# Optimization experiments

Measured on AMD Instinct MI355X. Metric: run time of the kernel, lower is better.

Reference implementation:

```python
"""Hybrid bidirectional encoder trunk: DEPTH post-norm (DeepNorm) layers.

Each layer:
  x <- LN1(alpha*x + 0.5*SwiGLU_1(x))                  (macaron half-step FFN)
  x <- LN2(alpha*x + W_o [DiffAttn(x) ; SWA_sink(x)])   (parallel head groups)
  x <- LN3(alpha*x + 0.5*SwiGLU_2(x))                  (macaron half-step FFN)
The mixer uses ONE combined input projection whose columns are split into the
differential-attention head group and the windowed GQA (with sink logits) head
group; both groups use rotary positions; outputs are concatenated over head
groups and passed through ONE output projection.

Inputs: x (BATCH, SEQ, D_MODEL) float32, positions (BATCH, SEQ) int32, weights.
Output: (BATCH, SEQ, D_MODEL).
"""
import math
import jax, jax.numpy as jnp
from jax import lax

D_MODEL = 1024
BATCH = 16
SEQ = 4096
DEPTH = 4

HEAD_DIM = 64
MIX_WIDTH = D_MODEL
DIFF_WIDTH = MIX_WIDTH // 2
DIFF_HEADS = DIFF_WIDTH // (2 * HEAD_DIM)
SWA_WIDTH = MIX_WIDTH - DIFF_WIDTH
SWA_Q_HEADS = SWA_WIDTH // HEAD_DIM
SWA_KV_HEADS = 2
SWA_GROUP = SWA_Q_HEADS // SWA_KV_HEADS
WINDOW = 128
BLOCK = 128
D_FF = ((8 * D_MODEL // 3 + 127) // 128) * 128
ROPE_THETA = 10000.0
ALPHA = (2.0 * DEPTH) ** 0.25
BETA = (8.0 * DEPTH) ** -0.25
LN_EPS = 1e-5
RMS_EPS = 1e-5

DQ = DIFF_HEADS * 2 * HEAD_DIM
DK = DIFF_HEADS * 2 * HEAD_DIM
DV = DIFF_HEADS * 2 * HEAD_DIM
SQ = SWA_Q_HEADS * HEAD_DIM
SK = SWA_KV_HEADS * HEAD_DIM
SV = SWA_KV_HEADS * HEAD_DIM
IN_COLS = DQ + DK + DV + SQ + SK + SV


def layer_norm(x, g, b):
    xf = x.astype(jnp.float32)
    mu = jnp.mean(xf, axis=-1, keepdims=True)
    var = jnp.mean(jnp.square(xf - mu), axis=-1, keepdims=True)
    y = (xf - mu) * lax.rsqrt(var + LN_EPS) * g.astype(jnp.float32) + b.astype(jnp.float32)
    return y.astype(x.dtype)


def swiglu(x, w_in, w_out):
    h = x @ w_in
    gate, up = h[..., :D_FF], h[..., D_FF:]
    return (jax.nn.silu(gate) * up) @ w_out


def rope_tables(positions):
    inv = jnp.power(ROPE_THETA, -jnp.arange(0, HEAD_DIM, 2, dtype=jnp.float32) / HEAD_DIM)
    ang = positions.astype(jnp.float32)[..., None] * inv
    ang = jnp.concatenate([ang, ang], axis=-1)[:, :, None, :]
    return jnp.cos(ang), jnp.sin(ang)


def apply_rope(t, cos, sin):
    half = HEAD_DIM // 2
    t1, t2 = t[..., :half], t[..., half:]
    rot = jnp.concatenate([-t2, t1], axis=-1)
    return (t * cos.astype(t.dtype) + rot * sin.astype(t.dtype)).astype(t.dtype)


def diff_attention(q, k, v, lam, subln_g, lambda_init):
    """Bidirectional differential attention, swept over 128-query blocks.
    q, k: (B,S,H,2,Dh) (rotary applied); v: (B,S,H,2Dh); lam: scalar."""
    B, S = q.shape[0], q.shape[1]
    nb = S // BLOCK
    scale = HEAD_DIM ** -0.5
    qb = q.reshape(B, nb, BLOCK, DIFF_HEADS, 2, HEAD_DIM).transpose(1, 0, 2, 3, 4, 5)

    def one_block(q_blk):
        s = jnp.einsum('bqhcd,bkhcd->bhcqk', q_blk, k).astype(jnp.float32) * scale
        p = jax.nn.softmax(s, axis=-1)
        a = p[:, :, 0] - lam * p[:, :, 1]
        return jnp.einsum('bhqk,bkhe->bqhe', a.astype(v.dtype), v)

    o = lax.map(one_block, qb)
    o = o.transpose(1, 0, 2, 3, 4).reshape(B, S, DIFF_HEADS, 2 * HEAD_DIM)
    of = o.astype(jnp.float32)
    of = of * lax.rsqrt(jnp.mean(jnp.square(of), axis=-1, keepdims=True) + RMS_EPS)
    of = of * subln_g.astype(jnp.float32) * (1.0 - lambda_init)
    return of.astype(v.dtype).reshape(B, S, DIFF_WIDTH)


def band_mask(S):
    nb = S // BLOCK
    qpos = jnp.arange(nb)[:, None, None] * BLOCK + jnp.arange(BLOCK)[None, :, None]
    kpos = (jnp.arange(nb)[:, None, None] - 1) * BLOCK + jnp.arange(3 * BLOCK)[None, None, :]
    return (jnp.abs(qpos - kpos) <= WINDOW) & (kpos >= 0) & (kpos < S)


def swa_sink_attention(q, k, v, sink, mask):
    """Centred sliding-window GQA (|i-j| <= WINDOW) with a per-head sink logit,
    computed in banded blocks. q: (B,S,Hq,Dh); k, v: (B,S,Hkv,Dh); sink: (Hq,)."""
    B, S = q.shape[0], q.shape[1]
    nb = S // BLOCK
    scale = HEAD_DIM ** -0.5
    qb = q.reshape(B, nb, BLOCK, SWA_KV_HEADS, SWA_GROUP, HEAD_DIM)

    def band(t):
        tp = jnp.pad(t, ((0, 0), (BLOCK, BLOCK), (0, 0), (0, 0)))
        tp = tp.reshape(B, nb + 2, BLOCK, SWA_KV_HEADS, HEAD_DIM)
        return jnp.concatenate([tp[:, :-2], tp[:, 1:-1], tp[:, 2:]], axis=2)

    kb, vb = band(k), band(v)
    s = jnp.einsum('bnqhgd,bnkhd->bnhgqk', qb, kb).astype(jnp.float32) * scale
    s = jnp.where(mask[None, :, None, None, :, :], s, -jnp.inf)
    sk = sink.astype(jnp.float32).reshape(1, 1, SWA_KV_HEADS, SWA_GROUP, 1, 1)
    m = jnp.maximum(jnp.max(s, axis=-1, keepdims=True), sk)
    e = jnp.exp(s - m)
    p = e / (jnp.sum(e, axis=-1, keepdims=True) + jnp.exp(sk - m))
    o = jnp.einsum('bnhgqk,bnkhd->bnqhgd', p.astype(v.dtype), vb)
    return o.reshape(B, S, SWA_WIDTH)


def hybrid_mixer(x, cos, sin, mask, w_in, w_out, lam_vec, subln_g, sink, lambda_init):
    B, S = x.shape[0], x.shape[1]
    h = x @ w_in
    o0 = 0
    dq = h[..., o0:o0 + DQ]; o0 += DQ
    dk = h[..., o0:o0 + DK]; o0 += DK
    dv = h[..., o0:o0 + DV]; o0 += DV
    sq = h[..., o0:o0 + SQ]; o0 += SQ
    sk = h[..., o0:o0 + SK]; o0 += SK
    sv = h[..., o0:o0 + SV]

    dq = apply_rope(dq.reshape(B, S, 2 * DIFF_HEADS, HEAD_DIM), cos, sin)
    dk = apply_rope(dk.reshape(B, S, 2 * DIFF_HEADS, HEAD_DIM), cos, sin)
    dq = dq.reshape(B, S, DIFF_HEADS, 2, HEAD_DIM)
    dk = dk.reshape(B, S, DIFF_HEADS, 2, HEAD_DIM)
    dv = dv.reshape(B, S, DIFF_HEADS, 2 * HEAD_DIM)
    lv = lam_vec.astype(jnp.float32)
    lam = jnp.exp(jnp.sum(lv[0] * lv[1])) - jnp.exp(jnp.sum(lv[2] * lv[3])) + lambda_init
    y_diff = diff_attention(dq, dk, dv, lam, subln_g, lambda_init)

    sq = apply_rope(sq.reshape(B, S, SWA_Q_HEADS, HEAD_DIM), cos, sin)
    sk = apply_rope(sk.reshape(B, S, SWA_KV_HEADS, HEAD_DIM), cos, sin)
    sv = sv.reshape(B, S, SWA_KV_HEADS, HEAD_DIM)
    y_swa = swa_sink_attention(sq, sk, sv, sink, mask)

    return jnp.concatenate([y_diff, y_swa], axis=-1) @ w_out


def setup_inputs(seed: int = 0) -> dict:
    key = jax.random.key(seed)
    ks = jax.random.split(key, 14)
    f32 = jnp.float32
    x = jax.random.normal(ks[0], (BATCH, SEQ, D_MODEL), f32)
    positions = jnp.broadcast_to(jnp.arange(SEQ, dtype=jnp.int32)[None, :], (BATCH, SEQ))
    col_scale = jnp.concatenate([
        jnp.ones((DQ + DK,), f32), jnp.full((DV,), BETA, f32),
        jnp.ones((SQ + SK,), f32), jnp.full((SV,), BETA, f32)])
    w_in = jax.random.normal(ks[1], (DEPTH, D_MODEL, IN_COLS), f32) * (D_MODEL ** -0.5) * col_scale
    w_out = jax.random.normal(ks[2], (DEPTH, MIX_WIDTH, D_MODEL), f32) * (MIX_WIDTH ** -0.5) * BETA
    diff_lambda = jax.random.normal(ks[3], (DEPTH, 4, HEAD_DIM), f32) * 0.1
    diff_subln_g = 1.0 + 0.02 * jax.random.normal(ks[4], (DEPTH, 2 * HEAD_DIM), f32)
    swa_sink = 0.5 * jax.random.normal(ks[5], (DEPTH, SWA_Q_HEADS), f32)
    ffn1_w_in = jax.random.normal(ks[6], (DEPTH, D_MODEL, 2 * D_FF), f32) * (D_MODEL ** -0.5)
    ffn1_w_out = jax.random.normal(ks[7], (DEPTH, D_FF, D_MODEL), f32) * (D_FF ** -0.5) * BETA
    ffn2_w_in = jax.random.normal(ks[8], (DEPTH, D_MODEL, 2 * D_FF), f32) * (D_MODEL ** -0.5)
    ffn2_w_out = jax.random.normal(ks[9], (DEPTH, D_FF, D_MODEL), f32) * (D_FF ** -0.5) * BETA
    ln_g = 1.0 + 0.02 * jax.random.normal(ks[10], (DEPTH, 3, D_MODEL), f32)
    ln_b = 0.02 * jax.random.normal(ks[11], (DEPTH, 3, D_MODEL), f32)
    return {"x": x, "positions": positions, "w_in": w_in, "w_out": w_out,
            "diff_lambda": diff_lambda, "diff_subln_g": diff_subln_g, "swa_sink": swa_sink,
            "ffn1_w_in": ffn1_w_in, "ffn1_w_out": ffn1_w_out,
            "ffn2_w_in": ffn2_w_in, "ffn2_w_out": ffn2_w_out,
            "ln_g": ln_g, "ln_b": ln_b}


def reference(x, positions, w_in, w_out, diff_lambda, diff_subln_g, swa_sink,
              ffn1_w_in, ffn1_w_out, ffn2_w_in, ffn2_w_out, ln_g, ln_b):
    S = x.shape[1]
    cos, sin = rope_tables(positions)
    mask = band_mask(S)
    for l in range(DEPTH):
        lambda_init = 0.8 - 0.6 * math.exp(-0.3 * l)
        x = layer_norm(ALPHA * x + 0.5 * swiglu(x, ffn1_w_in[l], ffn1_w_out[l]), ln_g[l, 0], ln_b[l, 0])
        mix = hybrid_mixer(x, cos, sin, mask, w_in[l], w_out[l], diff_lambda[l],
                           diff_subln_g[l], swa_sink[l], lambda_init)
        x = layer_norm(ALPHA * x + mix, ln_g[l, 1], ln_b[l, 1])
        x = layer_norm(ALPHA * x + 0.5 * swiglu(x, ffn2_w_in[l], ffn2_w_out[l]), ln_g[l, 2], ln_b[l, 2])
    return x
```

## Files before the change

### kernel.hip

```cpp
#include <hip/hip_runtime.h>
#include <hip/hip_cooperative_groups.h>
#include <cstdio>
#include <cstdint>
#include <cmath>
namespace cg = cooperative_groups;
namespace pg8 {
#define PG8_LAS __attribute__((address_space(3)))
typedef unsigned short bf16_t;
typedef short bf16x8 __attribute__((ext_vector_type(8)));
typedef float f32x4 __attribute__((ext_vector_type(4)));
typedef unsigned u32x4 __attribute__((ext_vector_type(4)));
constexpr int BM = 256, BK = 64, HALF = 128, HTB = HALF * BK * 2  , STAGE_BYTES = 8 * HTB, NXCD = 8, WGM = 8;

__host__ __device__ __forceinline__ int lds_byte(int r, int c) { const int st = (r >> 4) * 2 + (c >> 5), rr = r & 15, cc = c & 31, ob = rr * 64 + cc * 2; return st * 1024 + (ob ^ (((ob >> 9) & 1) << 5)); }
__host__ __device__ __forceinline__ void stage_rc(int b, int& R, int& C) { const int st = b / 1024, sb = b % 1024, swz = sb ^ (((sb >> 9) & 1) << 5); R = (st >> 1) * 16 + swz / 64; C = (st & 1) * 32 + (swz % 64) / 2; }
__host__ __device__ __forceinline__ int perm32(int rho) { const int n = rho >> 4, i = rho & 15; return 8 * (i >> 2) + 4 * n + (i & 3); }

struct Unit { int pm, pn; };
struct Gemm { const bf16_t* A; const bf16_t* Bt; int M, N, K; };

struct StaticOrder {
    int nM, nN, nwg, G, c;
    __host__ __device__ void init(int M, int N, int G_, int c_) { nM = M / BM; nN = N / BM; nwg = nM * nN; G = G_; c = c_; }
    __host__ __device__ bool next(int i, Unit& u) const {
        const long L = (long)i * G + c; if (L >= nwg) return false;
        int wgid = (int)L; { const int q = nwg / NXCD, r = nwg % NXCD, xcd = wgid % NXCD, off = wgid / NXCD; wgid = (xcd < r ? xcd * (q + 1) : r * (q + 1) + (xcd - r) * q) + off; }
        const int nig = WGM * nN, gid = wgid / nig, fm = gid * WGM, gsz = (nM - fm) < WGM ? (nM - fm) : WGM;
        u.pm = fm + ((wgid % nig) % gsz); u.pn = (wgid % nig) / gsz; return true;
    }
    __device__ __forceinline__ void a_ready(const Unit&) const {}
    __device__ __forceinline__ void done(const Unit&) const {}
};

typedef float f32x2_t __attribute__((ext_vector_type(2))); typedef __bf16 bf16x2_t __attribute__((ext_vector_type(2)));
__device__ __forceinline__ unsigned cvtpk(float lo, float hi) { f32x2_t v = {lo, hi}; bf16x2_t b = __builtin_convertvector(v, bf16x2_t); return __builtin_bit_cast(unsigned, b); }
typedef _Float16 f16x8 __attribute__((ext_vector_type(8))); typedef _Float16 f16x2_t __attribute__((ext_vector_type(2)));
template <bool F16> __device__ __forceinline__ f32x4 mma16(bf16x8 a, bf16x8 b, f32x4 c) {
    if constexpr (F16) return __builtin_amdgcn_mfma_f32_16x16x32_f16(__builtin_bit_cast(f16x8, a), __builtin_bit_cast(f16x8, b), c, 0, 0, 0);
    else return __builtin_amdgcn_mfma_f32_16x16x32_bf16(a, b, c, 0, 0, 0);
}
__device__ __forceinline__ unsigned cvtpk_h(float lo, float hi) { f16x2_t v = {(_Float16)lo, (_Float16)hi}; return __builtin_bit_cast(unsigned, v); }
__device__ __forceinline__ float silu_f(float g) { return g * __builtin_amdgcn_rcpf(1.0f + __builtin_amdgcn_exp2f(-1.4426950408889634f * g)); }

typedef float f32x2v __attribute__((ext_vector_type(2)));
struct RowLN {
    const float* st; const float* cs; const float* bw;
    __device__ __forceinline__ void row(int r, float& a, float& c) const {
        if (st) { const f32x2v s = *(const f32x2v*)(st + 2 * (size_t)r); const float mu = s.x * (1.0f / 1024.0f), var = s.y * (1.0f / 1024.0f) - mu * mu; a = rsqrtf(var + 1e-5f); c = -a * mu; }
        else { a = 1.0f; c = 0.0f; }
    }
};
struct EpiSwiGLU {
    static constexpr bool PERM = true, AFTER_DRAIN = false, F16 = true;
    bf16_t* H; int ldh; RowLN ln;
    __device__ __forceinline__ void operator()(const f32x4 (&acc)[2][2][4][2], const Unit& u, int wr, int wc, int fr, int fq) const {
        const int row0 = u.pm * BM + wr * 64 + fr, col0 = u.pn * HALF + wc * 32 + 8 * fq, wrow0 = u.pn * BM + wc * 32 + 8 * fq;
        f32x4 cs[2][2], bw[2][2];
#pragma unroll
        for (int bj = 0; bj < 2; ++bj)
#pragma unroll
            for (int n = 0; n < 2; ++n) { const f32x4 z = (f32x4){0.f, 0.f, 0.f, 0.f}; cs[bj][n] = ln.st ? *(const f32x4*)(ln.cs + wrow0 + bj * HALF + 4 * n) : z; bw[bj][n] = ln.st ? *(const f32x4*)(ln.bw + wrow0 + bj * HALF + 4 * n) : z; }
#pragma unroll
        for (int ai = 0; ai < 2; ++ai)
#pragma unroll
            for (int m = 0; m < 4; ++m) {
                const int row = row0 + ai * HALF + m * 16; float a, c; ln.row(row, a, c);
                const f32x4 g0 = acc[ai][0][m][0] * a + cs[0][0] * c + bw[0][0], g1 = acc[ai][0][m][1] * a + cs[0][1] * c + bw[0][1];
                const f32x4 u0 = acc[ai][1][m][0] * a + cs[1][0] * c + bw[1][0], u1 = acc[ai][1][m][1] * a + cs[1][1] * c + bw[1][1];
                u32x4 w;
                w.x = cvtpk(silu_f(g0[0]) * u0[0], silu_f(g0[1]) * u0[1]); w.y = cvtpk(silu_f(g0[2]) * u0[2], silu_f(g0[3]) * u0[3]);
                w.z = cvtpk(silu_f(g1[0]) * u1[0], silu_f(g1[1]) * u1[1]); w.w = cvtpk(silu_f(g1[2]) * u1[2], silu_f(g1[3]) * u1[3]);
                *(u32x4*)(H + (size_t)row * ldh + col0) = w;
            }
    }
};
struct EpiRes {
    static constexpr bool PERM = true, AFTER_DRAIN = false, F16 = false;
    const float* x0; bf16_t* yh; const float* st; const float* g; const float* b; float* st_new; float alpha, s;
    __device__ __forceinline__ void operator()(const f32x4 (&acc)[2][2][4][2], const Unit& u, int wr, int wc, int fr, int fq) const {
        const int row0 = u.pm * BM + wr * 64 + fr, col0 = u.pn * BM + wc * 32 + 8 * fq;
        f32x4 gv[2][2], bv[2][2];
#pragma unroll
        for (int bj = 0; bj < 2; ++bj)
#pragma unroll
            for (int n = 0; n < 2; ++n) { gv[bj][n] = st ? *(const f32x4*)(g + col0 + bj * HALF + 4 * n) : (f32x4){1.f, 1.f, 1.f, 1.f}; bv[bj][n] = st ? *(const f32x4*)(b + col0 + bj * HALF + 4 * n) : (f32x4){0.f, 0.f, 0.f, 0.f}; }
#pragma unroll
        for (int ai = 0; ai < 2; ++ai)
#pragma unroll
            for (int m = 0; m < 4; ++m) {
                const int row = row0 + ai * HALF + m * 16; const size_t off = (size_t)row * 1024 + col0;
                float a = 1.0f, mu = 0.0f;
                if (st) { const f32x2v sv = *(const f32x2v*)(st + 2 * (size_t)row); mu = sv.x * (1.0f / 1024.0f); a = rsqrtf(sv.y * (1.0f / 1024.0f) - mu * mu + 1e-5f); }
                float s1 = 0.f, s2 = 0.f;
#pragma unroll
                for (int bj = 0; bj < 2; ++bj) {
                    f32x4 yp[2];
                    if (st) { const f16x8 hv = *(const f16x8*)(yh + off + bj * HALF);
                        yp[0] = (f32x4){(float)hv[0], (float)hv[1], (float)hv[2], (float)hv[3]}; yp[1] = (f32x4){(float)hv[4], (float)hv[5], (float)hv[6], (float)hv[7]}; }
                    else { yp[0] = *(const f32x4*)(x0 + off + bj * HALF); yp[1] = *(const f32x4*)(x0 + off + bj * HALF + 4); }
                    f32x4 y[2];
#pragma unroll
                    for (int n = 0; n < 2; ++n) { const f32x4 x = (yp[n] - mu) * a * gv[bj][n] + bv[bj][n];
                        y[n] = x * alpha + acc[ai][bj][m][n] * s;
                        s1 += (y[n][0] + y[n][1]) + (y[n][2] + y[n][3]); s2 += (y[n][0] * y[n][0] + y[n][1] * y[n][1]) + (y[n][2] * y[n][2] + y[n][3] * y[n][3]); }
                    u32x4 w; w.x = cvtpk_h(y[0][0], y[0][1]); w.y = cvtpk_h(y[0][2], y[0][3]); w.z = cvtpk_h(y[1][0], y[1][1]); w.w = cvtpk_h(y[1][2], y[1][3]);
                    *(u32x4*)(yh + off + bj * HALF) = w;
                }
                s1 += __shfl_xor(s1, 16); s1 += __shfl_xor(s1, 32); s2 += __shfl_xor(s2, 16); s2 += __shfl_xor(s2, 32);
                if (fq == 0) { atomicAdd(st_new + 2 * (size_t)row, s1); atomicAdd(st_new + 2 * (size_t)row + 1, s2); }
                if (m == 3) asm volatile("" ::: "memory");
            }
    }
};
struct EpiQKV {
    static constexpr bool PERM = true, AFTER_DRAIN = false, F16 = true;
    bf16_t* O; const float* rope; float qscale; RowLN ln;
    __device__ __forceinline__ void operator()(const f32x4 (&acc)[2][2][4][2], const Unit& u, int wr, int wc, int fr, int fq) const {
        const int pn = u.pn, row0 = u.pm * BM + wr * 64 + fr, col0 = pn * BM + wc * 32 + 8 * fq, i0 = 16 * (wc & 1) + 4 * fq;
        const bool anyrope = (pn != 4 && pn != 5);
        const float sc = (pn < 2 || pn == 6 || pn == 7) ? qscale : 1.0f;
        f32x4 cs[2][2], bw[2][2];
#pragma unroll
        for (int bj = 0; bj < 2; ++bj)
#pragma unroll
            for (int n = 0; n < 2; ++n) { cs[bj][n] = *(const f32x4*)(ln.cs + col0 + bj * HALF + 4 * n); bw[bj][n] = *(const f32x4*)(ln.bw + col0 + bj * HALF + 4 * n); }
#pragma unroll
        for (int ai = 0; ai < 2; ++ai)
#pragma unroll
            for (int m = 0; m < 4; ++m) {
                const int row = row0 + ai * HALF + m * 16; float a, c; ln.row(row, a, c);
                f32x4 cs4 = (f32x4){1.f, 1.f, 1.f, 1.f}, sn = (f32x4){0.f, 0.f, 0.f, 0.f};
                if (anyrope) { cs4 = *(const f32x4*)(rope + (size_t)row * 64 + i0); sn = *(const f32x4*)(rope + (size_t)row * 64 + 32 + i0); }
#pragma unroll
                for (int bj = 0; bj < 2; ++bj) {
                    const bool rp = anyrope && !(pn == 8 && bj == 1);
                    f32x4 v0 = acc[ai][bj][m][0] * a + cs[bj][0] * c + bw[bj][0], v1 = acc[ai][bj][m][1] * a + cs[bj][1] * c + bw[bj][1];
                    if (rp) {
                        const f32x4 a0 = v0, a1 = v1;
                        v0[0] = a0[0] * cs4[0] - a0[1] * sn[0]; v0[1] = a0[1] * cs4[0] + a0[0] * sn[0];
                        v0[2] = a0[2] * cs4[1] - a0[3] * sn[1]; v0[3] = a0[3] * cs4[1] + a0[2] * sn[1];
                        v1[0] = a1[0] * cs4[2] - a1[1] * sn[2]; v1[1] = a1[1] * cs4[2] + a1[0] * sn[2];
                        v1[2] = a1[2] * cs4[3] - a1[3] * sn[3]; v1[3] = a1[3] * cs4[3] + a1[2] * sn[3];
                    }
                    v0 = v0 * sc; v1 = v1 * sc;
                    u32x4 w; w.x = cvtpk(v0[0], v0[1]); w.y = cvtpk(v0[2], v0[3]); w.z = cvtpk(v1[0], v1[1]); w.w = cvtpk(v1[2], v1[3]);
                    *(u32x4*)(O + (size_t)row * 2304 + col0 + bj * HALF) = w;
                }
            }
    }
};

template <class Epi, class Sched, bool ALIGN_EPI = false, bool SP2 = false>
__device__ __forceinline__ void gemm_phase(PG8_LAS unsigned char* lds, const Gemm g, const Sched& S, const Epi& E) {
    int tid_ = threadIdx.x; asm volatile("" : "+v"(tid_));
    const int tid = tid_, wid = __builtin_amdgcn_readfirstlane(tid >> 6), lane = tid & 63, wr = wid >> 2, wc = wid & 3, fr = lane & 15, fq = lane >> 4;
    const int K = g.K, nt = K / BK;
    unsigned voffA[2], voffB[2];
#pragma unroll
    for (int i = 0; i < 2; ++i) { int R, C; stage_rc(tid * 16 + i * 8192, R, C); const int Rb = Epi::PERM ? ((R & ~31) + perm32(R & 31)) : R;
        voffA[i] = (unsigned)(R * K + C) * 2u; voffB[i] = (unsigned)(Rb * K + C) * 2u; }
    const size_t kstep = (size_t)(BK * 2);
    const size_t hstep = (size_t)HALF * K * 2;
    const size_t tstep = 2 * hstep;
    const unsigned ldsw = (unsigned)wid * 1024u;
    const int aoff = lds_byte(wr * 64 + fr, fq * 8), boff = lds_byte(wc * 32 + fr, fq * 8);
#define PG8_SA(b, h) (((b) * 2 + (h)) * HTB)
#define PG8_SB(b, h) ((4 + (b) * 2 + (h)) * HTB)
#define PG8_STAGE(bufoff, gbase, voff) do { _Pragma("unroll") for (int _i = 0; _i < 2; ++_i) \
        __builtin_amdgcn_global_load_lds((const unsigned*)((const char*)(gbase) + (voff)[_i]), (PG8_LAS unsigned*)(lds + (bufoff) + ldsw + _i * 8192), 16, 0, 0); } while (0)
#define PG8_LDA(dst, b, h) do { _Pragma("unroll") for (int m = 0; m < 4; ++m) _Pragma("unroll") for (int k = 0; k < 2; ++k) dst[m][k] = *(const PG8_LAS bf16x8*)(lds + PG8_SA(b, h) + aoff + m * 2048 + k * 1024); } while (0)
#define PG8_LDB(dst, b, h) do { _Pragma("unroll") for (int n = 0; n < 2; ++n) _Pragma("unroll") for (int k = 0; k < 2; ++k) dst[n][k] = *(const PG8_LAS bf16x8*)(lds + PG8_SB(b, h) + boff + n * 2048 + k * 1024); } while (0)
#define PG8_MMA(ai, bj, At, Bt) do { __builtin_amdgcn_s_setprio(1); _Pragma("unroll") for (int m = 0; m < 4; ++m) _Pragma("unroll") for (int n = 0; n < 2; ++n) _Pragma("unroll") for (int k = 0; k < 2; ++k) \
        acc[ai][bj][m][n] = mma16<Epi::F16>(Bt[n][k], At[m][k], acc[ai][bj][m][n]); __builtin_amdgcn_s_setprio(0); } while (0)
#define PG8_WAIT_V(n) asm volatile("s_waitcnt vmcnt(" #n ")" ::: "memory")
#define PG8_WAIT_L(n) asm volatile("s_waitcnt lgkmcnt(" #n ")" ::: "memory")
#define PG8_BAR __builtin_amdgcn_s_barrier()
#define PG8_SCHED __builtin_amdgcn_sched_barrier(0)
    Unit cur, nxt; int ui = 0;
    if (!S.next(0, cur)) return;
    f32x4 acc[2][2][4][2];
#pragma unroll
    for (int a = 0; a < 2; ++a)
#pragma unroll
        for (int b = 0; b < 2; ++b)
#pragma unroll
            for (int m = 0; m < 4; ++m)
#pragma unroll
                for (int n = 0; n < 2; ++n) acc[a][b][m][n] = (f32x4){0.f, 0.f, 0.f, 0.f};
    bf16x8 At[4][2], B0[2][2], B1[2][2];
    const char* cA = (const char*)g.A + (size_t)cur.pm * tstep; const char* cB = (const char*)g.Bt + (size_t)cur.pn * tstep;
    S.a_ready(cur);
    if constexpr (SP2) {
        PG8_STAGE(PG8_SB(0, 0), cB, voffB); PG8_STAGE(PG8_SB(0, 1), cB + hstep, voffB); PG8_STAGE(PG8_SA(0, 0), cA, voffA); PG8_STAGE(PG8_SA(0, 1), cA + hstep, voffA);
        if (wr == 1) PG8_BAR;
        PG8_WAIT_V(2); PG8_BAR;
        PG8_STAGE(PG8_SB(1, 0), cB + kstep, voffB); PG8_STAGE(PG8_SA(1, 0), cA + kstep, voffA); PG8_STAGE(PG8_SB(1, 1), cB + hstep + kstep, voffB);
        PG8_WAIT_V(6); PG8_BAR;
    } else {
        PG8_STAGE(PG8_SB(0, 0), cB, voffB); PG8_STAGE(PG8_SA(0, 0), cA, voffA); PG8_STAGE(PG8_SB(0, 1), cB + hstep, voffB); PG8_STAGE(PG8_SA(0, 1), cA + hstep, voffA);
        if (wr == 1) PG8_BAR;
        PG8_WAIT_V(4); PG8_BAR;
        PG8_STAGE(PG8_SB(1, 0), cB + kstep, voffB); PG8_STAGE(PG8_SA(1, 0), cA + kstep, voffA); PG8_STAGE(PG8_SB(1, 1), cB + hstep + kstep, voffB);
        PG8_WAIT_V(6); PG8_BAR;
    }
    for (;;) {
        const bool has_next = S.next(ui + 1, nxt);
        const char* nA = has_next ? (const char*)g.A + (size_t)nxt.pm * tstep : cA; const char* nB = has_next ? (const char*)g.Bt + (size_t)nxt.pn * tstep : cB;
        for (int t = 0; t < nt; t += 2) {
            const bool last = (t == nt - 2);
            const char* a1 = cA + (size_t)(t + 1) * kstep;
            const char* a2 = last ? nA : cA + (size_t)(t + 2) * kstep; const char* b2 = last ? nB : cB + (size_t)(t + 2) * kstep;
            const char* a3 = a2 + kstep; const char* b3 = b2 + kstep;
            if (last && has_next) S.a_ready(nxt);
            if constexpr (SP2) {
            PG8_LDB(B0, 0, 0); PG8_LDB(B1, 0, 1); PG8_SCHED; PG8_LDA(At, 0, 0); PG8_STAGE(PG8_SA(1, 1), a1 + hstep, voffA);
            PG8_WAIT_V(8); PG8_WAIT_L(0); PG8_BAR; PG8_MMA(0, 0, At, B0); PG8_MMA(0, 1, At, B1); PG8_BAR; PG8_SCHED;
            PG8_LDA(At, 0, 1); PG8_STAGE(PG8_SB(0, 0), b2, voffB); PG8_STAGE(PG8_SB(0, 1), b2 + hstep, voffB); PG8_STAGE(PG8_SA(0, 0), a2, voffA);
            PG8_WAIT_V(8); PG8_WAIT_L(0); PG8_BAR; PG8_MMA(1, 0, At, B0); PG8_MMA(1, 1, At, B1); PG8_BAR; PG8_SCHED;
            PG8_LDB(B0, 1, 0); PG8_LDB(B1, 1, 1); PG8_SCHED; PG8_LDA(At, 1, 0); PG8_STAGE(PG8_SA(0, 1), a2 + hstep, voffA);
            PG8_WAIT_V(8); PG8_WAIT_L(0); PG8_BAR; PG8_MMA(0, 0, At, B0); PG8_MMA(0, 1, At, B1); PG8_BAR; PG8_SCHED;
            PG8_LDA(At, 1, 1); PG8_STAGE(PG8_SB(1, 0), b3, voffB); PG8_STAGE(PG8_SB(1, 1), b3 + hstep, voffB); PG8_STAGE(PG8_SA(1, 0), a3, voffA);
            PG8_WAIT_V(8); PG8_WAIT_L(0); PG8_BAR; PG8_MMA(1, 0, At, B0); PG8_MMA(1, 1, At, B1); PG8_BAR; PG8_SCHED;
            } else {
            PG8_LDB(B0, 0, 0); PG8_SCHED; PG8_LDA(At, 0, 0); PG8_STAGE(PG8_SA(1, 1), a1 + hstep, voffA);
            PG8_WAIT_L(8); PG8_BAR; PG8_WAIT_L(0); PG8_MMA(0, 0, At, B0); PG8_BAR; PG8_SCHED;
            PG8_LDB(B1, 0, 1); PG8_STAGE(PG8_SB(0, 0), b2, voffB);
            PG8_BAR; PG8_WAIT_L(0); PG8_MMA(0, 1, At, B1); PG8_BAR;
            PG8_LDA(At, 0, 1); PG8_STAGE(PG8_SA(0, 0), a2, voffA);
            PG8_BAR; PG8_WAIT_L(0); PG8_MMA(1, 0, At, B0); PG8_BAR; PG8_SCHED;
            PG8_STAGE(PG8_SB(0, 1), b2 + hstep, voffB);
            PG8_WAIT_V(6); PG8_BAR; PG8_MMA(1, 1, At, B1); PG8_BAR;
            PG8_LDB(B0, 1, 0); PG8_SCHED; PG8_LDA(At, 1, 0); PG8_STAGE(PG8_SA(0, 1), a2 + hstep, voffA);
            PG8_WAIT_L(8); PG8_BAR; PG8_WAIT_L(0); PG8_MMA(0, 0, At, B0); PG8_BAR; PG8_SCHED;
            PG8_LDB(B1, 1, 1); PG8_STAGE(PG8_SB(1, 0), b3, voffB);
            PG8_BAR; PG8_WAIT_L(0); PG8_MMA(0, 1, At, B1); PG8_BAR;
            PG8_LDA(At, 1, 1); PG8_STAGE(PG8_SA(1, 0), a3, voffA);
            PG8_BAR; PG8_WAIT_L(0); PG8_MMA(1, 0, At, B0); PG8_BAR; PG8_SCHED;
            PG8_STAGE(PG8_SB(1, 1), b3 + hstep, voffB);
            PG8_WAIT_V(6); PG8_BAR; PG8_MMA(1, 1, At, B1); PG8_BAR;
            }
        }
        if constexpr (ALIGN_EPI) { if (wr == 0) PG8_BAR; }
        if constexpr (!Epi::AFTER_DRAIN) { E(acc, cur, wr, wc, fr, fq); S.done(cur); }
        if (!has_next) break;
#pragma unroll
        for (int a = 0; a < 2; ++a)
#pragma unroll
            for (int b = 0; b < 2; ++b)
#pragma unroll
                for (int m = 0; m < 4; ++m)
#pragma unroll
                    for (int n = 0; n < 2; ++n) acc[a][b][m][n] = (f32x4){0.f, 0.f, 0.f, 0.f};
        cur = nxt; cA = nA; cB = nB; ++ui;
        if constexpr (ALIGN_EPI) { if (wr == 1) PG8_BAR; }
    }
    PG8_WAIT_V(0);
    if constexpr (!ALIGN_EPI) { if (wr == 0) PG8_BAR; }
    PG8_BAR;
    if constexpr (Epi::AFTER_DRAIN) { E.fused(acc, cur, wr, wc, fr, fq, lds, wid, lane); S.done(cur); }
#undef PG8_SA
#undef PG8_SB
#undef PG8_STAGE
#undef PG8_LDA
#undef PG8_LDB
#undef PG8_MMA
#undef PG8_WAIT_V
#undef PG8_WAIT_L
#undef PG8_BAR
#undef PG8_SCHED
}
}

namespace att {
using pg8::bf16_t; using pg8::bf16x8; using pg8::f32x4; using pg8::u32x4; using pg8::cvtpk;
#define ALDS __attribute__((address_space(3)))
typedef float f32x16 __attribute__((ext_vector_type(16)));
typedef short s16x4 __attribute__((ext_vector_type(4)));
typedef unsigned u32x2 __attribute__((ext_vector_type(2)));
constexpr int PITCH = 2304;
constexpr float THR = 8.0f;
__device__ __forceinline__ void glds16(const void* gsrc, unsigned lds_dst) { unsigned keep;
    asm volatile("s_mov_b32 %0, m0\n\ts_mov_b32 m0, %2\n\ts_nop 0\n\tglobal_load_lds_dwordx4 %1, off\n\ts_mov_b32 m0, %0" : "=&s"(keep) : "v"(gsrc), "s"(lds_dst) : "memory"); }
__device__ __forceinline__ unsigned rfl(unsigned v) { return (unsigned)__builtin_amdgcn_readfirstlane((int)v); }
__device__ __forceinline__ int pi23(int x) { return (x & ~12) | ((x & 4) << 1) | ((x & 8) >> 1); }
__device__ __forceinline__ s16x4 vtr(const ALDS unsigned char* p) { return __builtin_bit_cast(s16x4, __builtin_amdgcn_ds_read_tr16_b64_v4i16((ALDS s16x4*)p)); }
__device__ __forceinline__ float halfswap_max(float v) { auto rr = __builtin_amdgcn_permlane32_swap(__float_as_uint(v), __float_as_uint(v), false, false); return fmaxf(__uint_as_float(rr[0]), __uint_as_float(rr[1])); }
__device__ __forceinline__ float halfswap_sum(float v) { auto rr = __builtin_amdgcn_permlane32_swap(__float_as_uint(v), __float_as_uint(v), false, false); return __uint_as_float(rr[0]) + __uint_as_float(rr[1]); }

template <int DV, bool BAND>
__device__ __forceinline__ float attn_core(ALDS unsigned char* ring, const int wid, const int lane,
                                           const bf16_t* Qw, const bf16_t* ksrc, const bf16_t* vsrc, const int koff,
                                           const int t0, const int t1, const int tq, const int qpos, const float m_init, float l, f32x16 (&o)[DV / 32]) {
    constexpr int NDB = DV / 32, SLOT = (DV == 128) ? 32768 : 16384, VOFF = (DV == 128) ? 16384 : 8192, ROWB = DV * 2, NP = (DV == 128) ? 4 : 2;
    const int r32 = lane & 31, hi = lane >> 5;
    const unsigned ring_a = (unsigned)(uintptr_t)ring;
    bf16x8 qr[4];
#pragma unroll
    for (int d0 = 0; d0 < 4; ++d0) qr[d0] = *(const bf16x8*)(Qw + (size_t)r32 * PITCH + d0 * 16 + hi * 8);
#define ATT_ISSUE(t_, so_) do { const size_t go_ = (size_t)(t_) * (64 * PITCH); const unsigned d_ = ring_a + (unsigned)(so_) + (unsigned)wid * 1024u; \
        glds16(ksrc + go_, rfl(d_)); \
        if (DV == 128) { glds16(ksrc + go_ + 64, rfl(d_ + 8192u)); glds16(vsrc + go_, rfl(ring_a + (unsigned)(so_) + (unsigned)VOFF + (unsigned)wid * 2048u)); \
                         glds16(vsrc + go_ + 4 * PITCH, rfl(ring_a + (unsigned)(so_) + (unsigned)VOFF + (unsigned)wid * 2048u + 1024u)); } \
        else { glds16(vsrc + go_, rfl(d_ + (unsigned)VOFF)); } } while (0)
    ATT_ISSUE(t0, 0);
    { const int tn = (t0 + 1 < t1) ? t0 + 1 : t1 - 1; ATT_ISSUE(tn, SLOT); }
    const int g = (lane >> 4) & 1, q4 = (lane & 15) >> 2, p = lane & 3, sw = (DV == 128) ? q4 : (q4 >> 1);
    int va[NDB];
#pragma unroll
    for (int db = 0; db < NDB; ++db) va[db] = VOFF + (8 * hi + q4) * ROWB + ((db ^ sw) << 6) + (2 * g + (p >> 1)) * 16 + 8 * (p & 1);
    const int ka = koff + hi * 1024 + r32 * 16;
    float m = m_init;
    f32x16 negm;
#pragma unroll
    for (int r = 0; r < 16; ++r) negm[r] = -m;
#pragma unroll
    for (int db = 0; db < NDB; ++db)
#pragma unroll
        for (int r = 0; r < 16; ++r) o[db][r] = 0.f;
    if (wid >= 4) __builtin_amdgcn_s_setprio(1);
    int s_cur = 0, s_n2 = 2 * SLOT;
    for (int t = t0; t < t1; ++t) {
        asm volatile("s_waitcnt vmcnt(%0)" :: "n"(NP) : "memory");
        asm volatile("s_waitcnt lgkmcnt(0)\n\ts_barrier" ::: "memory");
        { const int tn = (t + 2 < t1) ? t + 2 : t1 - 1; ATT_ISSUE(tn, s_n2); }
        const ALDS unsigned char* sb = ring + s_cur;
        f32x16 p0 = negm, p1 = negm;
        bf16x8 kf[8];
#pragma unroll
        for (int d0 = 0; d0 < 4; ++d0) { kf[2 * d0] = *(const ALDS bf16x8*)(sb + ka + d0 * 2048); kf[2 * d0 + 1] = *(const ALDS bf16x8*)(sb + ka + d0 * 2048 + 512); }
        s16x4 vlo[2][NDB], vhh[2][NDB];
#pragma unroll
        for (int db = 0; db < NDB; ++db) { vlo[0][db] = vtr(sb + va[db]); vhh[0][db] = vtr(sb + va[db] + 4 * ROWB); }
        __builtin_amdgcn_sched_barrier(0);
#pragma unroll
        for (int d0 = 0; d0 < 4; ++d0) {
            p0 = __builtin_amdgcn_mfma_f32_32x32x16_bf16(kf[2 * d0], qr[d0], p0, 0, 0, 0);
            p1 = __builtin_amdgcn_mfma_f32_32x32x16_bf16(kf[2 * d0 + 1], qr[d0], p1, 0, 0, 0);
        }
        if (BAND) {
            if (t == tq - 2 || t == tq + 2) {
                const int rel0 = t * 64 + 8 * hi - qpos;
#pragma unroll
                for (int r = 0; r < 16; ++r) { const int rel = rel0 + 16 * (r >> 3) + (r & 7);
                    if (rel < -128 || rel > 128) p0[r] = -INFINITY;
                    if (rel + 32 < -128 || rel + 32 > 128) p1[r] = -INFINITY; }
            }
        }
        float mx = fmaxf(p0[0], p1[0]);
#pragma unroll
        for (int r = 1; r < 16; ++r) mx = fmaxf(fmaxf(mx, p0[r]), p1[r]);
        mx = halfswap_max(mx);
        const bool first = (!BAND) && (t == t0);
        const float dl = first ? mx : ((mx > THR) ? mx : 0.f);
        if (__any(dl != 0.f)) {
            m += dl;
#pragma unroll
            for (int r = 0; r < 16; ++r) { p0[r] -= dl; p1[r] -= dl; negm[r] = -m; }
            const float f = first ? 1.f : __builtin_amdgcn_exp2f(-dl);
            l *= f;
#pragma unroll
            for (int db = 0; db < NDB; ++db)
#pragma unroll
                for (int r = 0; r < 16; ++r) o[db][r] *= f;
        }
        float ssum = 0.f;
        bf16x8 pf;
#define ATT_EXP_SLICE(P_, B_, DST_) do { u32x4 w_; \
        P_[B_ + 0] = __builtin_amdgcn_exp2f(P_[B_ + 0]); P_[B_ + 1] = __builtin_amdgcn_exp2f(P_[B_ + 1]); P_[B_ + 2] = __builtin_amdgcn_exp2f(P_[B_ + 2]); P_[B_ + 3] = __builtin_amdgcn_exp2f(P_[B_ + 3]); \
        P_[B_ + 4] = __builtin_amdgcn_exp2f(P_[B_ + 4]); P_[B_ + 5] = __builtin_amdgcn_exp2f(P_[B_ + 5]); P_[B_ + 6] = __builtin_amdgcn_exp2f(P_[B_ + 6]); P_[B_ + 7] = __builtin_amdgcn_exp2f(P_[B_ + 7]); \
        ssum += ((P_[B_ + 0] + P_[B_ + 1]) + (P_[B_ + 2] + P_[B_ + 3])) + ((P_[B_ + 4] + P_[B_ + 5]) + (P_[B_ + 6] + P_[B_ + 7])); \
        w_.x = cvtpk(P_[B_ + 0], P_[B_ + 1]); w_.y = cvtpk(P_[B_ + 2], P_[B_ + 3]); w_.z = cvtpk(P_[B_ + 4], P_[B_ + 5]); w_.w = cvtpk(P_[B_ + 6], P_[B_ + 7]); DST_ = __builtin_bit_cast(bf16x8, w_); } while (0)
        ATT_EXP_SLICE(p0, 0, pf);
        __builtin_amdgcn_sched_barrier(0);
#pragma unroll
        for (int ks = 0; ks < 4; ++ks) {
            bf16x8 pfn = pf;
            if (ks + 1 < 4) {
#pragma unroll
                for (int db = 0; db < NDB; ++db) { vlo[(ks + 1) & 1][db] = vtr(sb + va[db] + (ks + 1) * (16 * ROWB)); vhh[(ks + 1) & 1][db] = vtr(sb + va[db] + (ks + 1) * (16 * ROWB) + 4 * ROWB); }
            }
#pragma unroll
            for (int db = 0; db < NDB; ++db) {
                const s16x4 lo = vlo[ks & 1][db], hh = vhh[ks & 1][db];
                const bf16x8 vf = (bf16x8){lo[0], lo[1], lo[2], lo[3], hh[0], hh[1], hh[2], hh[3]};
                o[db] = __builtin_amdgcn_mfma_f32_32x32x16_bf16(vf, pf, o[db], 0, 0, 0);
            }
            if (ks == 0) ATT_EXP_SLICE(p0, 8, pfn);
            if (ks == 1) ATT_EXP_SLICE(p1, 0, pfn);
            if (ks == 2) ATT_EXP_SLICE(p1, 8, pfn);
            if (ks + 1 < 4) {
                __builtin_amdgcn_sched_group_barrier(0x100, 2 * NDB, 0);
#pragma unroll
                for (int db = 0; db < NDB; ++db) { __builtin_amdgcn_sched_group_barrier(0x008, 1, 0); __builtin_amdgcn_sched_group_barrier(0x002, 20 / NDB, 0); }
            }
            __builtin_amdgcn_sched_barrier(0);
            pf = pfn;
        }
#undef ATT_EXP_SLICE
        l += ssum;
        s_cur = (s_cur == 2 * SLOT) ? 0 : s_cur + SLOT; s_n2 = (s_n2 == 2 * SLOT) ? 0 : s_n2 + SLOT;
    }
    __builtin_amdgcn_s_setprio(0);
    asm volatile("s_waitcnt vmcnt(0) lgkmcnt(0)\n\ts_barrier" ::: "memory");
#undef ATT_ISSUE
    return l;
}

__device__ __forceinline__ void diff_unit(ALDS unsigned char* ring, const int wid, int lane, const bf16_t* qkv, bf16_t* ymix, const int u, const float lam, const float post, const float* subg) {
    asm volatile("" : "+v"(lane));
    const int bh = u >> 5, qb = u & 31, b = bh >> 2, h = bh & 3, comp = wid >> 2, wq = wid & 3, r32 = lane & 31, hi = lane >> 5;
    const size_t rowbase = (size_t)b * 4096;
    const int q0 = qb * 128 + wq * 32;
    const bf16_t* Qw = qkv + (rowbase + q0) * PITCH + h * 128 + comp * 64;
    const bf16_t* ksrc = qkv + (rowbase + pi23(lane)) * PITCH + 512 + h * 128 + wid * 8;
    const bf16_t* vsrc = qkv + (rowbase + 8 * wid + (lane >> 4)) * PITCH + 1024 + h * 128 + (((lane & 15) ^ ((lane >> 4) << 2)) * 8);
    f32x16 o[4];
    float l = attn_core<128, false>(ring, wid, lane, Qw, ksrc, vsrc, comp * 8192, 0, 64, 0, 0, 0.f, 0.f, o);
    l = halfswap_sum(l);
    const float inv = 1.0f / l;
    ALDS f32x4* X = (ALDS f32x4*)ring + (size_t)wq * (16 * 64);
    if (comp == 1) {
#pragma unroll
        for (int db = 0; db < 4; ++db)
#pragma unroll
            for (int rq = 0; rq < 4; ++rq) X[(db * 4 + rq) * 64 + lane] = (f32x4){o[db][4 * rq] * inv, o[db][4 * rq + 1] * inv, o[db][4 * rq + 2] * inv, o[db][4 * rq + 3] * inv};
    }
    asm volatile("s_waitcnt lgkmcnt(0)\n\ts_barrier" ::: "memory");
    if (comp == 0) {
        float ss = 0.f;
#pragma unroll
        for (int db = 0; db < 4; ++db)
#pragma unroll
            for (int rq = 0; rq < 4; ++rq) { const f32x4 o2 = X[(db * 4 + rq) * 64 + lane];
#pragma unroll
                for (int e = 0; e < 4; ++e) { const float d = o[db][4 * rq + e] * inv - lam * o2[e]; o[db][4 * rq + e] = d; ss += d * d; } }
        ss = halfswap_sum(ss);
        const float rs = rsqrtf(ss * (1.0f / 128.0f) + 1e-5f) * post;
        bf16_t* orow = ymix + (rowbase + q0 + r32) * 1024 + h * 128 + 4 * hi;
#pragma unroll
        for (int db = 0; db < 4; ++db)
#pragma unroll
            for (int rq = 0; rq < 4; ++rq) { const f32x4 gv = *(const f32x4*)(subg + 32 * db + 8 * rq + 4 * hi);
                u32x2 w; w.x = cvtpk(o[db][4 * rq] * rs * gv[0], o[db][4 * rq + 1] * rs * gv[1]); w.y = cvtpk(o[db][4 * rq + 2] * rs * gv[2], o[db][4 * rq + 3] * rs * gv[3]);
                *(u32x2*)(orow + 32 * db + 8 * rq) = w; }
    }
    asm volatile("s_waitcnt lgkmcnt(0)\n\ts_barrier" ::: "memory");
}

__device__ __forceinline__ void swa_unit(ALDS unsigned char* ring, const int wid, int lane, const bf16_t* qkv, bf16_t* ymix, const int u, const float* sink) {
    asm volatile("" : "+v"(lane));
    const int bkv = u >> 6, qblk = u & 63, b = bkv >> 1, kvh = bkv & 1, head = kvh * 4 + (wid >> 1), r32 = lane & 31, hi = lane >> 5;
    const size_t rowbase = (size_t)b * 4096;
    const int q0 = qblk * 64 + (wid & 1) * 32;
    const bf16_t* Qw = qkv + (rowbase + q0) * PITCH + 1536 + head * 64;
    const bf16_t* ksrc = qkv + (rowbase + pi23(lane)) * PITCH + 2048 + kvh * 64 + wid * 8;
    const bf16_t* vsrc = qkv + (rowbase + 8 * wid + (lane >> 3)) * PITCH + 2176 + kvh * 64 + (((lane & 7) ^ (((lane >> 4) & 1) << 2)) * 8);
    const int t0 = (qblk - 2 > 0) ? qblk - 2 : 0, t1 = ((qblk + 2 < 63) ? qblk + 2 : 63) + 1;
    f32x16 o[2];
    float l = attn_core<64, true>(ring, wid, lane, Qw, ksrc, vsrc, 0, t0, t1, qblk, q0 + r32, sink[head] * 1.4426950408889634f, (hi == 0) ? 1.0f : 0.0f, o);
    l = halfswap_sum(l);
    const float inv = 1.0f / l;
    bf16_t* orow = ymix + (rowbase + q0 + r32) * 1024 + 512 + head * 64 + 4 * hi;
#pragma unroll
    for (int db = 0; db < 2; ++db)
#pragma unroll
        for (int rq = 0; rq < 4; ++rq) { u32x2 w; w.x = cvtpk(o[db][4 * rq] * inv, o[db][4 * rq + 1] * inv); w.y = cvtpk(o[db][4 * rq + 2] * inv, o[db][4 * rq + 3] * inv);
            *(u32x2*)(orow + 32 * db + 8 * rq) = w; }
}
}

#ifndef REP_ATT
#define REP_ATT 1
#endif
#ifndef REP_G1
#define REP_G1 1
#endif
#ifndef REP_SYNC
#define REP_SYNC 1
#endif
#ifndef REP_LN
#define REP_LN 1
#endif
#ifndef REP_PRO
#define REP_PRO 1
#endif
constexpr int NWAVES = 8;
constexpr int M = 65536, D = 1024, FF = 2816, NIN = 2304, SEQ = 4096, DEPTH = 4;
constexpr size_t MiB = 1u << 20;
constexpr size_t W1_OFF = 0, W1_B = (size_t)2 * FF * D * 2, W2_OFF = W1_OFF + W1_B, W2_B = (size_t)D * FF * 2, WIN_OFF = W2_OFF + W2_B, WIN_B = (size_t)NIN * D * 2,
                 WO_OFF = WIN_OFF + WIN_B, WO_B = (size_t)D * D * 2, W3_OFF = WO_OFF + WO_B, W4_OFF = W3_OFF + W1_B, WL_STRIDE = W4_OFF + W2_B;
constexpr size_t WS_W = 0, WS_ROPE = 160 * MiB, WS_XB = 176 * MiB, WS_H = 304 * MiB, WS_YM = 656 * MiB, WS_CSBW = 784 * MiB, WS_ST = 785 * MiB, WS_CTL = 786 * MiB, WS_END = 787 * MiB;
constexpr size_t CTL_ZERO_BYTES = 16384;
constexpr int CSBW_N = 2 * FF;
static_assert((size_t)DEPTH * 3 * 2 * CSBW_N * 4 <= MiB && (size_t)2 * M * 2 * 4 <= MiB, "aux map");
static_assert(WL_STRIDE * DEPTH <= WS_ROPE && WS_ROPE + (size_t)M * 64 * 4 <= WS_XB && WS_XB + (size_t)M * D * 2 <= WS_H && WS_H + (size_t)M * FF * 2 <= WS_YM && WS_YM + (size_t)M * D * 2 <= WS_END, "d_ws map");
constexpr int LDS_BYTES = 147456;
constexpr float ALPHA = 1.681792830507429f;
constexpr float QSCALE = 0.125f * 1.4426950408889634f;

typedef unsigned short bf16;
typedef float f32x4 __attribute__((ext_vector_type(4)));
typedef unsigned v4u __attribute__((ext_vector_type(4)));
typedef unsigned v2u __attribute__((ext_vector_type(2)));
using pg8::cvtpk;

struct Args { const float* in[13]; float* out; unsigned char* ws; float inv[32]; float lam_init[4]; };

__device__ __forceinline__ float wave_sum(float v) {
#pragma unroll
    for (int o = 1; o < 64; o <<= 1) v += __shfl_xor(v, o);
    return v;
}
__device__ __forceinline__ int src_col(int type, int n) {
    if (type == 1) { const int pn = n >> 8, w = n & 255; return (w < 128) ? (128 * pn + w) : (FF + 128 * pn + (w - 128)); }
    if (type == 2) { const bool rp = (n < 1024) || (n >= 1536 && n < 2176); return rp ? ((n & ~63) + ((n & 63) >> 1) + 32 * (n & 1)) : n; }
    return n;
}
template <bool F16> __device__ __forceinline__ void transpose_item(const float* W, int K, int N, int type, const float* gk, bf16* WT, ALDS float* scr, int item, int lane) {
    const int nblk = N / 32, kb = item / nblk, nb = item % nblk, k0 = 64 * kb, n0 = 32 * nb;
    const int sc = src_col(type, n0 + (lane & 31));
#pragma unroll 8
    for (int i = 0; i < 32; ++i) { const int kk = 2 * i + (lane >> 5); scr[kk * 33 + (lane & 31)] = W[(size_t)(k0 + kk) * N + sc] * (gk ? gk[k0 + kk] : 1.0f); }
    asm volatile("s_waitcnt lgkmcnt(0)" ::: "memory");
    const int c = lane & 7;
#pragma unroll
    for (int j = 0; j < 4; ++j) { const int n = (lane >> 3) + 8 * j; const ALDS float* s = scr + (8 * c) * 33 + n;
        v4u o; if (F16) { o.x = pg8::cvtpk_h(s[0 * 33], s[1 * 33]); o.y = pg8::cvtpk_h(s[2 * 33], s[3 * 33]); o.z = pg8::cvtpk_h(s[4 * 33], s[5 * 33]); o.w = pg8::cvtpk_h(s[6 * 33], s[7 * 33]); }
        else { o.x = cvtpk(s[0 * 33], s[1 * 33]); o.y = cvtpk(s[2 * 33], s[3 * 33]); o.z = cvtpk(s[4 * 33], s[5 * 33]); o.w = cvtpk(s[6 * 33], s[7 * 33]); }
        *(v4u*)(WT + (size_t)(n0 + n) * K + k0 + 8 * c) = o; }
    asm volatile("s_waitcnt lgkmcnt(0)" ::: "memory");
}
__device__ __forceinline__ void sincos_f32angle(float ang, float& c, float& s) {
    const double a = (double)ang, k = __builtin_rint(a * 0.63661977236758134308);
    double r = __builtin_fma(-k, 1.57079632679489655800e+00, a); r = __builtin_fma(-k, 6.12323399573676603587e-17, r);
    const double r2 = r * r;
    double sp = -1.0 / 1307674368000.0; sp = sp * r2 + 1.0 / 6227020800.0; sp = sp * r2 - 1.0 / 39916800.0; sp = sp * r2 + 1.0 / 362880.0; sp = sp * r2 - 1.0 / 5040.0; sp = sp * r2 + 1.0 / 120.0; sp = sp * r2 - 1.0 / 6.0;
    const double sn = r + r * r2 * sp;
    double cp = 1.0 / 20922789888000.0; cp = cp * r2 - 1.0 / 87178291200.0; cp = cp * r2 + 1.0 / 479001600.0; cp = cp * r2 - 1.0 / 3628800.0; cp = cp * r2 + 1.0 / 40320.0; cp = cp * r2 - 1.0 / 720.0; cp = cp * r2 + 1.0 / 24.0; cp = cp * r2 - 0.5;
    const double cn = 1.0 + r2 * cp;
    const int q = ((int)k) & 3;
    const double cc = (q == 0) ? cn : (q == 1) ? -sn : (q == 2) ? -cn : sn;
    const double ss = (q == 0) ? sn : (q == 1) ? cn : (q == 2) ? -sn : -cn;
    c = (float)cc; s = (float)ss;
}
__device__ __forceinline__ void ln_row(const float* xrow, const float* g, const float* bta, float* orow, bf16* brow, int lane) {
    asm volatile("" : "+v"(lane));
    const f32x4* xr = (const f32x4*)xrow + lane;
    f32x4 v[4]; float s = 0.f;
#pragma unroll
    for (int j = 0; j < 4; ++j) { v[j] = xr[64 * j]; s += (v[j][0] + v[j][1]) + (v[j][2] + v[j][3]); }
    const float mean = wave_sum(s) * (1.f / D); float s2 = 0.f;
#pragma unroll
    for (int j = 0; j < 4; ++j) { v[j] = v[j] - mean; s2 += (v[j][0] * v[j][0] + v[j][1] * v[j][1]) + (v[j][2] * v[j][2] + v[j][3] * v[j][3]); }
    const float rstd = 1.0f / sqrtf(wave_sum(s2) * (1.f / D) + 1e-5f);
#pragma unroll
    for (int j = 0; j < 4; ++j) { const f32x4 gg = *((const f32x4*)g + lane + 64 * j), bb = *((const f32x4*)bta + lane + 64 * j);
        const f32x4 y = v[j] * rstd * gg + bb;
        *((f32x4*)orow + lane + 64 * j) = y;
        v2u w; w.x = cvtpk(y[0], y[1]); w.y = cvtpk(y[2], y[3]); *((v2u*)brow + lane + 64 * j) = w; }
}

#define XB_TMO      128
#define XB_XCNT(j)  (256  + 64 * (j))
#define XB_XSUB(j)  (1280 + 64 * (j))
#define XB_XGEN(j)  (2304 + 64 * (j))
#define XB_TOP      3328
#define XB_TOPGEN   3392
#define XCD_BAR_WORDS 3456
#define XB_SPIN_CAP (1u << 18)

__device__ __forceinline__ unsigned xb_ld(unsigned* p)              { return __hip_atomic_load(p, __ATOMIC_RELAXED, __HIP_MEMORY_SCOPE_AGENT); }
__device__ __forceinline__ unsigned xb_add(unsigned* p, unsigned v) { return __hip_atomic_fetch_add(p, v, __ATOMIC_RELAXED, __HIP_MEMORY_SCOPE_AGENT); }
__device__ __forceinline__ unsigned xb_xcc_id() { return (unsigned)__builtin_amdgcn_s_getreg((3 << 11) | 20) & 0xFu; }
#define XB_SPIN(cond, bar) do { unsigned _sp = 0; while (cond) { __builtin_amdgcn_s_sleep(1); \
    if ((++_sp & 255u) == 0u) { if (xb_ld(&(bar)[XB_TMO])) break; if (_sp > XB_SPIN_CAP) { atomicAdd(&(bar)[XB_TMO], 1u); break; } } } } while (0)

struct XcdBarrier {
    unsigned* bar; unsigned x;
    volatile ALDS unsigned* st;
};

__device__ __forceinline__ XcdBarrier xcd_barrier_post(unsigned* bar, volatile ALDS unsigned* st) {
    XcdBarrier b; b.bar = bar; b.x = xb_xcc_id(); b.st = st;
    if (threadIdx.x == 0) (void)xb_add(&bar[XB_XCNT(b.x)], 1u);
    return b;
}
__device__ __forceinline__ void xcd_barrier_complete(unsigned* bar, unsigned x, unsigned& nloc, unsigned& nx) {
    const unsigned G = gridDim.x * gridDim.y * gridDim.z;
    unsigned sum, cnt, mine, sp = 0u;
    for (;;) {
        sum = 0u; cnt = 0u; mine = 0u;
#pragma unroll
        for (unsigned j = 0; j < 16; ++j) { const unsigned c = xb_ld(&bar[XB_XCNT(j)]); sum += c; cnt += (c > 0u) ? 1u : 0u; mine = (j == x) ? c : mine; }
        if (sum == G) break;
        __builtin_amdgcn_s_sleep(1);
        if ((++sp & 255u) == 0u) { if (xb_ld(&bar[XB_TMO])) break; if (sp > XB_SPIN_CAP) { atomicAdd(&bar[XB_TMO], 1u); break; } }
    }
    nloc = mine > 0u ? mine : 1u; nx = cnt > 0u ? cnt : 1u;
}

__device__ __forceinline__ void xcd_barrier(const XcdBarrier& b) {
    asm volatile("s_waitcnt vmcnt(0)" ::: "memory");
    __syncthreads();
    if (threadIdx.x == 0) {
        unsigned* bar = b.bar;
        __builtin_amdgcn_s_waitcnt(0);
        unsigned nloc = b.st[0], nx = b.st[1];
        if (nloc == 0u) { xcd_barrier_complete(bar, b.x, nloc, nx); b.st[0] = nloc; b.st[1] = nx; }
        const unsigned old = xb_add(&bar[XB_XSUB(b.x)], 1u);
        const unsigned gen = old / nloc;
        if (old + 1u == (gen + 1u) * nloc) {
            __builtin_amdgcn_fence(__ATOMIC_RELEASE, "agent");
            asm volatile("s_waitcnt vmcnt(0)" ::: "memory");
            const unsigned og = xb_add(&bar[XB_TOP], 1u);
            const unsigned tg = og / nx;
            if (og + 1u == (tg + 1u) * nx) xb_add(&bar[XB_TOPGEN], 1u);
            else XB_SPIN(xb_ld(&bar[XB_TOPGEN]) == tg, bar);
            __builtin_amdgcn_fence(__ATOMIC_ACQUIRE, "agent");
            xb_add(&bar[XB_XGEN(b.x)], 1u);
            asm volatile("s_waitcnt vmcnt(0)" ::: "memory");
        } else {
            XB_SPIN(xb_ld(&bar[XB_XGEN(b.x)]) == gen, bar);
            __builtin_amdgcn_fence(__ATOMIC_ACQUIRE, "agent");
            asm volatile("s_waitcnt vmcnt(0)" ::: "memory");
        }
    }
    __syncthreads();
}

__device__ __forceinline__ void ln_row_h(const bf16* hrow, const float* g, const float* bta, float* orow, int lane) {
    asm volatile("" : "+v"(lane));
    typedef _Float16 h4 __attribute__((ext_vector_type(4)));
    f32x4 v[4]; float s = 0.f;
#pragma unroll
    for (int j = 0; j < 4; ++j) { const h4 h = *((const h4*)hrow + lane + 64 * j); v[j] = (f32x4){(float)h[0], (float)h[1], (float)h[2], (float)h[3]}; s += (v[j][0] + v[j][1]) + (v[j][2] + v[j][3]); }
    const float mean = wave_sum(s) * (1.f / D); float s2 = 0.f;
#pragma unroll
    for (int j = 0; j < 4; ++j) { v[j] = v[j] - mean; s2 += (v[j][0] * v[j][0] + v[j][1] * v[j][1]) + (v[j][2] * v[j][2] + v[j][3] * v[j][3]); }
    const float rstd = 1.0f / sqrtf(wave_sum(s2) * (1.f / D) + 1e-5f);
#pragma unroll
    for (int j = 0; j < 4; ++j) { const f32x4 gg = *((const f32x4*)g + lane + 64 * j), bb = *((const f32x4*)bta + lane + 64 * j);
        *((f32x4*)orow + lane + 64 * j) = v[j] * rstd * gg + bb; }
}

__global__ void __launch_bounds__(NWAVES * 64, 2) fwd_megakernel(Args args) {
    extern __shared__ __attribute__((aligned(16))) unsigned char lds_raw[];
    cg::grid_group grid = cg::this_grid();
#define GSYNC() xcd_barrier(bar)
    ALDS unsigned char* lds = (ALDS unsigned char*)lds_raw;
    const int tid = threadIdx.x, lane = tid & 63, wave = __builtin_amdgcn_readfirstlane(tid >> 6);
    const int G = gridDim.x, bx = blockIdx.x, vcu = (G % 8 == 0) ? (bx % 8) * (G / 8) + bx / 8 : bx;
    unsigned char* ws = args.ws;
    const float* x_in = args.in[0]; const int* positions = (const int*)args.in[1];
    float* out = args.out;
    bf16* XB = (bf16*)(ws + WS_XB); bf16* HB = (bf16*)(ws + WS_H); bf16* QKV = (bf16*)(ws + WS_H); bf16* YM = (bf16*)(ws + WS_YM);
    float* ROPE = (float*)(ws + WS_ROPE); float* CSBW = (float*)(ws + WS_CSBW); float* ST = (float*)(ws + WS_ST);
    const int gw = vcu * NWAVES + wave, NGW = G * NWAVES;
    volatile ALDS unsigned* bst = (volatile ALDS unsigned*)(lds + 131072 + 8192);
    if (tid < 2) bst[tid] = 0u;
    __syncthreads();
    XcdBarrier bar = xcd_barrier_post((unsigned*)(ws + WS_CTL), bst);

    for (int rep = 0; rep < REP_PRO; ++rep) {
        ALDS float* scr = (ALDS float*)(lds + wave * 16384);
        constexpr int I1 = (D / 64) * (2 * FF / 32), I2 = (FF / 64) * (D / 32), I3 = (D / 64) * (NIN / 32), I4 = (D / 64) * (D / 32), IL = 2 * I1 + 2 * I2 + I3 + I4;
        for (int it = gw; it < IL * DEPTH; it += NGW) {
            const int l = it / IL; int r = it % IL;
            unsigned char* wl = ws + WS_W + (size_t)l * WL_STRIDE;
            if (r < I1) { transpose_item<true>(args.in[7] + (size_t)l * D * 2 * FF, D, 2 * FF, 1, (l > 0) ? args.in[11] + (size_t)((l - 1) * 3 + 2) * D : nullptr, (bf16*)(wl + W1_OFF), scr, r, lane); continue; } r -= I1;
            if (r < I2) { transpose_item<false>(args.in[8] + (size_t)l * FF * D, FF, D, 0, nullptr, (bf16*)(wl + W2_OFF), scr, r, lane); continue; } r -= I2;
            if (r < I3) { transpose_item<true>(args.in[2] + (size_t)l * D * NIN, D, NIN, 2, args.in[11] + (size_t)(l * 3) * D, (bf16*)(wl + WIN_OFF), scr, r, lane); continue; } r -= I3;
            if (r < I4) { transpose_item<false>(args.in[3] + (size_t)l * D * D, D, D, 0, nullptr, (bf16*)(wl + WO_OFF), scr, r, lane); continue; } r -= I4;
            if (r < I1) { transpose_item<true>(args.in[9] + (size_t)l * D * 2 * FF, D, 2 * FF, 1, args.in[11] + (size_t)(l * 3 + 1) * D, (bf16*)(wl + W3_OFF), scr, r, lane); continue; } r -= I1;
            transpose_item<false>(args.in[10] + (size_t)l * FF * D, FF, D, 0, nullptr, (bf16*)(wl + W4_OFF), scr, r, lane);
        }
        const size_t gt = (size_t)vcu * (NWAVES * 64) + tid, GT = (size_t)G * NWAVES * 64;
        for (size_t i = gt; i < (size_t)M * D / 4; i += GT) { const f32x4 v = *((const f32x4*)x_in + i); v2u w; w.x = pg8::cvtpk_h(v[0], v[1]); w.y = pg8::cvtpk_h(v[2], v[3]); *((v2u*)XB + i) = w; }
        for (size_t i = gt; i < (size_t)M * 32; i += GT) { const int row = (int)(i >> 5), k = (int)(i & 31); float c, s; sincos_f32angle((float)positions[row] * args.inv[k], c, s);
            ROPE[(size_t)row * 64 + k] = c; ROPE[(size_t)row * 64 + 32 + k] = s; }
        for (size_t i = gt; i < (size_t)M * 2; i += GT) ST[i] = 0.f;
        {
            ALDS float* red = (ALDS float*)(lds + 131072);
            constexpr int CG0 = 2 * FF / 64, CG1 = NIN / 64, CGL = 2 * CG0 + CG1;
            for (int cgi = vcu; cgi < CGL * DEPTH; cgi += G) {
                const int l = cgi / CGL; int r = cgi % CGL; int j = 0;
                if (r >= CG0) { r -= CG0; j = 1; if (r >= CG1) { r -= CG1; j = 2; } }
                const int lnidx = (j == 0) ? (l - 1) * 3 + 2 : (j == 1) ? l * 3 : l * 3 + 1;
                if (lnidx < 0) continue;
                const int N = (j == 1) ? NIN : 2 * FF, type = (j == 1) ? 2 : 1;
                const float* W = (j == 0) ? args.in[7] + (size_t)l * D * 2 * FF : (j == 1) ? args.in[2] + (size_t)l * D * NIN : args.in[9] + (size_t)l * D * 2 * FF;
                const float* gk = args.in[11] + (size_t)lnidx * D; const float* bk = args.in[12] + (size_t)lnidx * D;
                const int n = r * 64 + lane, sc = src_col(type, n);
                float c1 = 0.f, b1 = 0.f;
#pragma unroll 16
                for (int k = wave * 128; k < wave * 128 + 128; ++k) { const float w = W[(size_t)k * N + sc]; const float gw = gk[k] * w;
                    c1 += (float)(_Float16)gw; b1 += bk[k] * w; }
                red[(wave * 64 + lane) * 2] = c1; red[(wave * 64 + lane) * 2 + 1] = b1;
                __syncthreads();
                if (wave == 0) { float cc = 0.f, bb = 0.f;
#pragma unroll
                    for (int w8 = 0; w8 < 8; ++w8) { cc += red[(w8 * 64 + lane) * 2]; bb += red[(w8 * 64 + lane) * 2 + 1]; }
                    float* dst = CSBW + (size_t)((l * 3 + j) * 2) * CSBW_N; dst[n] = cc; dst[CSBW_N + n] = bb; }
                __syncthreads();
            }
        }
    }
    grid.sync();

#define ZERO_ST(buf_) do { int t_ = tid; asm volatile("" : "+v"(t_)); float* z_ = ST + (size_t)(buf_) * M * 2; for (int i_ = vcu * (NWAVES * 64) + t_; i_ < M * 2; i_ += G * NWAVES * 64) { z_[i_] = 0.f; asm volatile("" : "+v"(i_)); } } while (0)
    for (int l = 0; l < DEPTH; ++l) {
        unsigned char* wl = ws + WS_W + (size_t)l * WL_STRIDE;
        const float* lng = args.in[11]; const float* lnb = args.in[12];
        { const int k = 3 * l; ZERO_ST(k & 1);
          const float* cb = CSBW + (size_t)((l * 3 + 0) * 2) * CSBW_N;
          pg8::Gemm g{XB, (const bf16*)(wl + W1_OFF), M, 2 * FF, D}; pg8::StaticOrder S; S.init(M, 2 * FF, G, bx);
          pg8::EpiSwiGLU E{HB, FF, pg8::RowLN{(k == 0) ? nullptr : ST + (size_t)((k - 1) & 1) * M * 2, cb, cb + CSBW_N}};
          for (int rep = 0; rep < REP_G1; ++rep) pg8::gemm_phase<pg8::EpiSwiGLU, pg8::StaticOrder, true, true>(lds, g, S, E); }
        GSYNC();
        { const int k = 3 * l;
          pg8::Gemm g{HB, (const bf16*)(wl + W2_OFF), M, D, FF}; pg8::StaticOrder S; S.init(M, D, G, bx);
          pg8::EpiRes E{x_in, XB, (k == 0) ? nullptr : ST + (size_t)((k - 1) & 1) * M * 2, lng + (size_t)(k > 0 ? k - 1 : 0) * D, lnb + (size_t)(k > 0 ? k - 1 : 0) * D, ST + (size_t)(k & 1) * M * 2, ALPHA, 0.5f};
          pg8::gemm_phase<pg8::EpiRes, pg8::StaticOrder, true, true>(lds, g, S, E); }
        GSYNC();
        { const int k = 3 * l + 1; ZERO_ST(k & 1);
          const float* cb = CSBW + (size_t)((l * 3 + 1) * 2) * CSBW_N;
          pg8::Gemm g{XB, (const bf16*)(wl + WIN_OFF), M, NIN, D}; pg8::StaticOrder S; S.init(M, NIN, G, bx);
          pg8::EpiQKV E{QKV, ROPE, QSCALE, pg8::RowLN{ST + (size_t)((k - 1) & 1) * M * 2, cb, cb + CSBW_N}};
          pg8::gemm_phase<pg8::EpiQKV, pg8::StaticOrder, true, true>(lds, g, S, E); }
        GSYNC();
        {
            const float* lv = args.in[4] + (size_t)l * 256;
            int la = lane; asm volatile("" : "+v"(la));
            const float a1 = wave_sum(lv[la] * lv[64 + la]), a2 = wave_sum(lv[128 + la] * lv[192 + la]);
            const float lam_init = args.lam_init[l], lam = expf(a1) - expf(a2) + lam_init;
            const float* subg = args.in[5] + (size_t)l * 128; const float* sink = args.in[6] + (size_t)l * 8;
            for (int rep = 0; rep < REP_ATT; ++rep) {
            for (int u = vcu; u < 2048; u += G) att::diff_unit(lds, wave, lane, QKV, YM, u, lam, 1.0f - lam_init, subg);
            for (int u = vcu; u < 2048; u += G) att::swa_unit(lds, wave, lane, QKV, YM, u, sink);
            }
        }
        GSYNC();
        { const int k = 3 * l + 1;
          pg8::Gemm g{YM, (const bf16*)(wl + WO_OFF), M, D, D}; pg8::StaticOrder S; S.init(M, D, G, bx);
          pg8::EpiRes E{x_in, XB, ST + (size_t)((k - 1) & 1) * M * 2, lng + (size_t)(k - 1) * D, lnb + (size_t)(k - 1) * D, ST + (size_t)(k & 1) * M * 2, ALPHA, 1.0f};
          pg8::gemm_phase<pg8::EpiRes, pg8::StaticOrder, true, true>(lds, g, S, E); }
        GSYNC();
        { const int k = 3 * l + 2; ZERO_ST(k & 1);
          const float* cb = CSBW + (size_t)((l * 3 + 2) * 2) * CSBW_N;
          pg8::Gemm g{XB, (const bf16*)(wl + W3_OFF), M, 2 * FF, D}; pg8::StaticOrder S; S.init(M, 2 * FF, G, bx);
          pg8::EpiSwiGLU E{HB, FF, pg8::RowLN{ST + (size_t)((k - 1) & 1) * M * 2, cb, cb + CSBW_N}};
          for (int rep = 0; rep < REP_G1; ++rep) pg8::gemm_phase<pg8::EpiSwiGLU, pg8::StaticOrder, true, true>(lds, g, S, E); }
        GSYNC();
        { const int k = 3 * l + 2;
          pg8::Gemm g{HB, (const bf16*)(wl + W4_OFF), M, D, FF}; pg8::StaticOrder S; S.init(M, D, G, bx);
          pg8::EpiRes E{x_in, XB, ST + (size_t)((k - 1) & 1) * M * 2, lng + (size_t)(k - 1) * D, lnb + (size_t)(k - 1) * D, ST + (size_t)(k & 1) * M * 2, ALPHA, 0.5f};
          pg8::gemm_phase<pg8::EpiRes, pg8::StaticOrder, true, true>(lds, g, S, E); }
        GSYNC();
    }
    for (int m = gw; m < M; m += NGW) ln_row_h(XB + (size_t)m * D, args.in[11] + (size_t)11 * D, args.in[12] + (size_t)11 * D, out + (size_t)m * D, lane);
}

extern "C" void kernel_launch(void* const* d_in, const int* in_sizes, int n_in, void* d_out, int out_size, void* d_ws, size_t ws_size, hipStream_t stream) {
    static int grid = 0;
    if (grid == 0) {
        if (n_in != 13 || in_sizes[0] != M * D || out_size != M * D || ws_size < WS_END) { fprintf(stderr, "kernel_launch: unexpected shapes (n_in %d, in0 %d, out %d, ws %zu); nothing launched\n", n_in, n_in > 0 ? in_sizes[0] : -1, out_size, ws_size); grid = -1; return; }
        int dev = 0, cus = 0, per_cu = 0;
        if (hipGetDevice(&dev) != hipSuccess || hipDeviceGetAttribute(&cus, hipDeviceAttributeMultiprocessorCount, dev) != hipSuccess) { grid = -1; return; }
        if (hipFuncSetAttribute((const void*)fwd_megakernel, hipFuncAttributeMaxDynamicSharedMemorySize, LDS_BYTES) != hipSuccess) { fprintf(stderr, "kernel_launch: hipFuncSetAttribute failed\n"); grid = -1; return; }
        if (hipOccupancyMaxActiveBlocksPerMultiprocessor(&per_cu, (const void*)fwd_megakernel, NWAVES * 64, LDS_BYTES) != hipSuccess || per_cu < 1) { fprintf(stderr, "kernel_launch: occupancy query gives %d\n", per_cu); per_cu = 1; }
        (void)hipGetLastError();
        grid = cus * 1;
    }
    if (grid < 0) return;
    if (hipMemsetAsync((char*)d_ws + WS_CTL, 0, CTL_ZERO_BYTES, stream) != hipSuccess) { fprintf(stderr, "kernel_launch: memset of the barrier words failed\n"); return; }
    Args a{};
    for (int i = 0; i < 13; ++i) a.in[i] = (const float*)d_in[i];
    a.out = (float*)d_out; a.ws = (unsigned char*)d_ws;
    for (int i = 0; i < 32; ++i) a.inv[i] = (float)pow(10000.0, -(double)(2 * i) / 64.0);
    for (int l = 0; l < 4; ++l) a.lam_init[l] = (float)(0.8 - 0.6 * exp(-0.3 * (double)l));
    void* kargs[] = {&a};
    const hipError_t e = hipLaunchCooperativeKernel((const void*)fwd_megakernel, dim3(grid), dim3(NWAVES * 64), kargs, LDS_BYTES, stream);
    if (e != hipSuccess) fprintf(stderr, "kernel_launch: cooperative launch failed: %s (grid %d)\n", hipGetErrorString(e), grid);
}
```

Baseline: 15.68 ms.

## Batch epilogue loads, permute down-proj columns, interleave attention prefetch with MFMAs

The residual epilogue now loads all f16 residual rows and LN stats for a half-tile up front, and the SwiGLU epilogue precomputes the per-row LN scale and shift before the math, so memory latency overlaps. A new column permutation (type 3) for the W2/W4/WO weight transposes gives each lane contiguous 32-column chunks, which changes the epilogue address pattern. The attention K/V prefetch for tile t+2 is split into pieces placed between the QK MFMAs. The diff-lambda scalars are precomputed once in the prologue, lane ids are recomputed via mbcnt to save VGPRs, and default-off profiling repetition knobs plus a null epilogue are added.

```diff
diff --git a/kernel.hip b/kernel.hip
--- a/kernel.hip
+++ b/kernel.hip
@@ -55,16 +55,19 @@
     bf16_t* H; int ldh; RowLN ln;
     __device__ __forceinline__ void operator()(const f32x4 (&acc)[2][2][4][2], const Unit& u, int wr, int wc, int fr, int fq) const {
         const int row0 = u.pm * BM + wr * 64 + fr, col0 = u.pn * HALF + wc * 32 + 8 * fq, wrow0 = u.pn * BM + wc * 32 + 8 * fq;
-        f32x4 cs[2][2], bw[2][2];
+        f32x4 cs[2][2], bw[2][2]; float ra[8], rc[8];
 #pragma unroll
         for (int bj = 0; bj < 2; ++bj)
 #pragma unroll
             for (int n = 0; n < 2; ++n) { const f32x4 z = (f32x4){0.f, 0.f, 0.f, 0.f}; cs[bj][n] = ln.st ? *(const f32x4*)(ln.cs + wrow0 + bj * HALF + 4 * n) : z; bw[bj][n] = ln.st ? *(const f32x4*)(ln.bw + wrow0 + bj * HALF + 4 * n) : z; }
 #pragma unroll
+        for (int i = 0; i < 8; ++i) ln.row(row0 + (i >> 2) * HALF + (i & 3) * 16, ra[i], rc[i]);
+        asm volatile("" ::: "memory");
+#pragma unroll
         for (int ai = 0; ai < 2; ++ai)
 #pragma unroll
             for (int m = 0; m < 4; ++m) {
-                const int row = row0 + ai * HALF + m * 16; float a, c; ln.row(row, a, c);
+                const int row = row0 + ai * HALF + m * 16; const float a = ra[ai * 4 + m], c = rc[ai * 4 + m];
                 const f32x4 g0 = acc[ai][0][m][0] * a + cs[0][0] * c + bw[0][0], g1 = acc[ai][0][m][1] * a + cs[0][1] * c + bw[0][1];
                 const f32x4 u0 = acc[ai][1][m][0] * a + cs[1][0] * c + bw[1][0], u1 = acc[ai][1][m][1] * a + cs[1][1] * c + bw[1][1];
                 u32x4 w;
@@ -78,38 +81,61 @@
     static constexpr bool PERM = true, AFTER_DRAIN = false, F16 = false;
     const float* x0; bf16_t* yh; const float* st; const float* g; const float* b; float* st_new; float alpha, s;
     __device__ __forceinline__ void operator()(const f32x4 (&acc)[2][2][4][2], const Unit& u, int wr, int wc, int fr, int fq) const {
-        const int row0 = u.pm * BM + wr * 64 + fr, col0 = u.pn * BM + wc * 32 + 8 * fq;
+        const int row0 = u.pm * BM + wr * 64 + fr, col0 = u.pn * BM + wc * 64 + 8 * fq;
         f32x4 gv[2][2], bv[2][2];
 #pragma unroll
         for (int bj = 0; bj < 2; ++bj)
 #pragma unroll
-            for (int n = 0; n < 2; ++n) { gv[bj][n] = st ? *(const f32x4*)(g + col0 + bj * HALF + 4 * n) : (f32x4){1.f, 1.f, 1.f, 1.f}; bv[bj][n] = st ? *(const f32x4*)(b + col0 + bj * HALF + 4 * n) : (f32x4){0.f, 0.f, 0.f, 0.f}; }
-#pragma unroll
-        for (int ai = 0; ai < 2; ++ai)
+            for (int n = 0; n < 2; ++n) { gv[bj][n] = st ? *(const f32x4*)(g + col0 + bj * 32 + 4 * n) : (f32x4){1.f, 1.f, 1.f, 1.f}; bv[bj][n] = st ? *(const f32x4*)(b + col0 + bj * 32 + 4 * n) : (f32x4){0.f, 0.f, 0.f, 0.f}; }
+#pragma unroll
+        for (int ai = 0; ai < 2; ++ai) {
+            f16x8 hv[4][2]; float ra[4], rmu[4];
 #pragma unroll
             for (int m = 0; m < 4; ++m) {
                 const int row = row0 + ai * HALF + m * 16; const size_t off = (size_t)row * 1024 + col0;
-                float a = 1.0f, mu = 0.0f;
-                if (st) { const f32x2v sv = *(const f32x2v*)(st + 2 * (size_t)row); mu = sv.x * (1.0f / 1024.0f); a = rsqrtf(sv.y * (1.0f / 1024.0f) - mu * mu + 1e-5f); }
+                ra[m] = 1.0f; rmu[m] = 0.0f;
+                if (st) {
+                    const f32x2v sv = *(const f32x2v*)(st + 2 * (size_t)row); rmu[m] = sv.x * (1.0f / 1024.0f); ra[m] = rsqrtf(sv.y * (1.0f / 1024.0f) - rmu[m] * rmu[m] + 1e-5f);
+                    hv[m][0] = *(const f16x8*)(yh + off); hv[m][1] = *(const f16x8*)(yh + off + 32);
+                }
+            }
+            asm volatile("" ::: "memory");
+#pragma unroll
+            for (int m = 0; m < 4; ++m) {
+                const int row = row0 + ai * HALF + m * 16; const size_t off = (size_t)row * 1024 + col0;
                 float s1 = 0.f, s2 = 0.f;
 #pragma unroll
                 for (int bj = 0; bj < 2; ++bj) {
                     f32x4 yp[2];
-                    if (st) { const f16x8 hv = *(const f16x8*)(yh + off + bj * HALF);
-                        yp[0] = (f32x4){(float)hv[0], (float)hv[1], (float)hv[2], (float)hv[3]}; yp[1] = (f32x4){(float)hv[4], (float)hv[5], (float)hv[6], (float)hv[7]}; }
-                    else { yp[0] = *(const f32x4*)(x0 + off + bj * HALF); yp[1] = *(const f32x4*)(x0 + off + bj * HALF + 4); }
+                    if (st) { const f16x8 h = hv[m][bj]; yp[0] = (f32x4){(float)h[0], (float)h[1], (float)h[2], (float)h[3]}; yp[1] = (f32x4){(float)h[4], (float)h[5], (float)h[6], (float)h[7]}; }
+                    else { yp[0] = *(const f32x4*)(x0 + off + bj * 32); yp[1] = *(const f32x4*)(x0 + off + bj * 32 + 4); }
                     f32x4 y[2];
 #pragma unroll
-                    for (int n = 0; n < 2; ++n) { const f32x4 x = (yp[n] - mu) * a * gv[bj][n] + bv[bj][n];
+                    for (int n = 0; n < 2; ++n) { const f32x4 x = (yp[n] - rmu[m]) * ra[m] * gv[bj][n] + bv[bj][n];
                         y[n] = x * alpha + acc[ai][bj][m][n] * s;
                         s1 += (y[n][0] + y[n][1]) + (y[n][2] + y[n][3]); s2 += (y[n][0] * y[n][0] + y[n][1] * y[n][1]) + (y[n][2] * y[n][2] + y[n][3] * y[n][3]); }
                     u32x4 w; w.x = cvtpk_h(y[0][0], y[0][1]); w.y = cvtpk_h(y[0][2], y[0][3]); w.z = cvtpk_h(y[1][0], y[1][1]); w.w = cvtpk_h(y[1][2], y[1][3]);
-                    *(u32x4*)(yh + off + bj * HALF) = w;
+                    *(u32x4*)(yh + off + bj * 32) = w;
                 }
                 s1 += __shfl_xor(s1, 16); s1 += __shfl_xor(s1, 32); s2 += __shfl_xor(s2, 16); s2 += __shfl_xor(s2, 32);
                 if (fq == 0) { atomicAdd(st_new + 2 * (size_t)row, s1); atomicAdd(st_new + 2 * (size_t)row + 1, s2); }
-                if (m == 3) asm volatile("" ::: "memory");
-            }
+            }
+            asm volatile("" ::: "memory");
+        }
+    }
+};
+struct EpiNull {
+    static constexpr bool PERM = true, AFTER_DRAIN = false, F16 = false;
+    float* sink;
+    __device__ __forceinline__ void operator()(const f32x4 (&acc)[2][2][4][2], const Unit& u, int wr, int wc, int fr, int fq) const {
+        f32x4 t = (f32x4){0.f, 0.f, 0.f, 0.f};
+#pragma unroll
+        for (int ai = 0; ai < 2; ++ai)
+#pragma unroll
+            for (int bj = 0; bj < 2; ++bj)
+#pragma unroll
+                for (int m = 0; m < 4; ++m) { t += acc[ai][bj][m][0]; t += acc[ai][bj][m][1]; }
+        if (t[0] + t[1] + t[2] + t[3] == 12345.678f) *sink = t[0];
     }
 };
 struct EpiQKV {
@@ -151,8 +177,8 @@
 };
 
 template <class Epi, class Sched, bool ALIGN_EPI = false, bool SP2 = false>
-__device__ __forceinline__ void gemm_phase(PG8_LAS unsigned char* lds, const Gemm g, const Sched& S, const Epi& E) {
-    int tid_ = threadIdx.x; asm volatile("" : "+v"(tid_));
+__device__ __forceinline__ void gemm_phase(PG8_LAS unsigned char* lds, const Gemm g, const Sched& S, const Epi& E, const int wave_in) {
+    int tid_; asm volatile("v_mbcnt_lo_u32_b32 %0, -1, 0\n\tv_mbcnt_hi_u32_b32 %0, -1, %0" : "=v"(tid_)); tid_ += 64 * wave_in;
     const int tid = tid_, wid = __builtin_amdgcn_readfirstlane(tid >> 6), lane = tid & 63, wr = wid >> 2, wc = wid & 3, fr = lane & 15, fq = lane >> 4;
     const int K = g.K, nt = K / BK;
     unsigned voffA[2], voffB[2];
@@ -302,6 +328,11 @@
         if (DV == 128) { glds16(ksrc + go_ + 64, rfl(d_ + 8192u)); glds16(vsrc + go_, rfl(ring_a + (unsigned)(so_) + (unsigned)VOFF + (unsigned)wid * 2048u)); \
                          glds16(vsrc + go_ + 4 * PITCH, rfl(ring_a + (unsigned)(so_) + (unsigned)VOFF + (unsigned)wid * 2048u + 1024u)); } \
         else { glds16(vsrc + go_, rfl(d_ + (unsigned)VOFF)); } } while (0)
+#define ATT_PIECE(i_, t_, so_) do { const size_t go_ = (size_t)(t_) * (64 * PITCH); const unsigned d_ = ring_a + (unsigned)(so_) + (unsigned)wid * 1024u; \
+        if (DV == 128) { if ((i_) == 0) glds16(ksrc + go_, rfl(d_)); else if ((i_) == 1) glds16(ksrc + go_ + 64, rfl(d_ + 8192u)); \
+                         else if ((i_) == 2) glds16(vsrc + go_, rfl(ring_a + (unsigned)(so_) + (unsigned)VOFF + (unsigned)wid * 2048u)); \
+                         else glds16(vsrc + go_ + 4 * PITCH, rfl(ring_a + (unsigned)(so_) + (unsigned)VOFF + (unsigned)wid * 2048u + 1024u)); } \
+        else { if ((i_) == 0) glds16(ksrc + go_, rfl(d_)); else if ((i_) == 2) glds16(vsrc + go_, rfl(d_ + (unsigned)VOFF)); } } while (0)
     ATT_ISSUE(t0, 0);
     { const int tn = (t0 + 1 < t1) ? t0 + 1 : t1 - 1; ATT_ISSUE(tn, SLOT); }
     const int g = (lane >> 4) & 1, q4 = (lane & 15) >> 2, p = lane & 3, sw = (DV == 128) ? q4 : (q4 >> 1);
@@ -322,7 +353,7 @@
     for (int t = t0; t < t1; ++t) {
         asm volatile("s_waitcnt vmcnt(%0)" :: "n"(NP) : "memory");
         asm volatile("s_waitcnt lgkmcnt(0)\n\ts_barrier" ::: "memory");
-        { const int tn = (t + 2 < t1) ? t + 2 : t1 - 1; ATT_ISSUE(tn, s_n2); }
+        const int tn = (t + 2 < t1) ? t + 2 : t1 - 1;
         const ALDS unsigned char* sb = ring + s_cur;
         f32x16 p0 = negm, p1 = negm;
         bf16x8 kf[8];
@@ -336,6 +367,9 @@
         for (int d0 = 0; d0 < 4; ++d0) {
             p0 = __builtin_amdgcn_mfma_f32_32x32x16_bf16(kf[2 * d0], qr[d0], p0, 0, 0, 0);
             p1 = __builtin_amdgcn_mfma_f32_32x32x16_bf16(kf[2 * d0 + 1], qr[d0], p1, 0, 0, 0);
+            __builtin_amdgcn_sched_barrier(0);
+            ATT_PIECE(d0, tn, s_n2);
+            __builtin_amdgcn_sched_barrier(0);
         }
         if (BAND) {
             if (t == tq - 2 || t == tq + 2) {
@@ -403,6 +437,7 @@
     __builtin_amdgcn_s_setprio(0);
     asm volatile("s_waitcnt vmcnt(0) lgkmcnt(0)\n\ts_barrier" ::: "memory");
 #undef ATT_ISSUE
+#undef ATT_PIECE
     return l;
 }
 
@@ -469,8 +504,23 @@
 }
 }
 
-#ifndef REP_ATT
-#define REP_ATT 1
+#ifndef REP_DIFF
+#define REP_DIFF 1
+#endif
+#ifndef REP_SWA
+#define REP_SWA 1
+#endif
+#ifndef REP_G3
+#define REP_G3 1
+#endif
+#ifndef REP_FOUT
+#define REP_FOUT 0
+#endif
+#ifndef REP_RES
+#define REP_RES 0
+#endif
+#ifndef REP_OPROJ
+#define REP_OPROJ 0
 #endif
 #ifndef REP_G1
 #define REP_G1 1
@@ -506,6 +556,7 @@
 
 struct Args { const float* in[13]; float* out; unsigned char* ws; float inv[32]; float lam_init[4]; };
 
+__device__ __forceinline__ int cur_lane() { int l; asm volatile("v_mbcnt_lo_u32_b32 %0, -1, 0\n\tv_mbcnt_hi_u32_b32 %0, -1, %0" : "=v"(l)); return l; }
 __device__ __forceinline__ float wave_sum(float v) {
 #pragma unroll
     for (int o = 1; o < 64; o <<= 1) v += __shfl_xor(v, o);
@@ -513,6 +564,7 @@
 }
 __device__ __forceinline__ int src_col(int type, int n) {
     if (type == 1) { const int pn = n >> 8, w = n & 255; return (w < 128) ? (128 * pn + w) : (FF + 128 * pn + (w - 128)); }
+    if (type == 3) { const int w = n & 255, bj = w >> 7, wc = (w >> 5) & 3, c = w & 31; return (n & ~255) + 64 * wc + 32 * bj + c; }
     if (type == 2) { const bool rp = (n < 1024) || (n >= 1536 && n < 2176); return rp ? ((n & ~63) + ((n & 63) >> 1) + 32 * (n & 1)) : n; }
     return n;
 }
@@ -654,7 +706,7 @@
     const float* x_in = args.in[0]; const int* positions = (const int*)args.in[1];
     float* out = args.out;
     bf16* XB = (bf16*)(ws + WS_XB); bf16* HB = (bf16*)(ws + WS_H); bf16* QKV = (bf16*)(ws + WS_H); bf16* YM = (bf16*)(ws + WS_YM);
-    float* ROPE = (float*)(ws + WS_ROPE); float* CSBW = (float*)(ws + WS_CSBW); float* ST = (float*)(ws + WS_ST);
+    float* ROPE = (float*)(ws + WS_ROPE); float* CSBW = (float*)(ws + WS_CSBW); float* ST = (float*)(ws + WS_ST); float* LAMV = (float*)(ws + WS_CSBW + 786432);
     const int gw = vcu * NWAVES + wave, NGW = G * NWAVES;
     volatile ALDS unsigned* bst = (volatile ALDS unsigned*)(lds + 131072 + 8192);
     if (tid < 2) bst[tid] = 0u;
@@ -668,16 +720,21 @@
             const int l = it / IL; int r = it % IL;
             unsigned char* wl = ws + WS_W + (size_t)l * WL_STRIDE;
             if (r < I1) { transpose_item<true>(args.in[7] + (size_t)l * D * 2 * FF, D, 2 * FF, 1, (l > 0) ? args.in[11] + (size_t)((l - 1) * 3 + 2) * D : nullptr, (bf16*)(wl + W1_OFF), scr, r, lane); continue; } r -= I1;
-            if (r < I2) { transpose_item<false>(args.in[8] + (size_t)l * FF * D, FF, D, 0, nullptr, (bf16*)(wl + W2_OFF), scr, r, lane); continue; } r -= I2;
+            if (r < I2) { transpose_item<false>(args.in[8] + (size_t)l * FF * D, FF, D, 3, nullptr, (bf16*)(wl + W2_OFF), scr, r, lane); continue; } r -= I2;
             if (r < I3) { transpose_item<true>(args.in[2] + (size_t)l * D * NIN, D, NIN, 2, args.in[11] + (size_t)(l * 3) * D, (bf16*)(wl + WIN_OFF), scr, r, lane); continue; } r -= I3;
-            if (r < I4) { transpose_item<false>(args.in[3] + (size_t)l * D * D, D, D, 0, nullptr, (bf16*)(wl + WO_OFF), scr, r, lane); continue; } r -= I4;
+            if (r < I4) { transpose_item<false>(args.in[3] + (size_t)l * D * D, D, D, 3, nullptr, (bf16*)(wl + WO_OFF), scr, r, lane); continue; } r -= I4;
             if (r < I1) { transpose_item<true>(args.in[9] + (size_t)l * D * 2 * FF, D, 2 * FF, 1, args.in[11] + (size_t)(l * 3 + 1) * D, (bf16*)(wl + W3_OFF), scr, r, lane); continue; } r -= I1;
-            transpose_item<false>(args.in[10] + (size_t)l * FF * D, FF, D, 0, nullptr, (bf16*)(wl + W4_OFF), scr, r, lane);
+            transpose_item<false>(args.in[10] + (size_t)l * FF * D, FF, D, 3, nullptr, (bf16*)(wl + W4_OFF), scr, r, lane);
         }
         const size_t gt = (size_t)vcu * (NWAVES * 64) + tid, GT = (size_t)G * NWAVES * 64;
         for (size_t i = gt; i < (size_t)M * D / 4; i += GT) { const f32x4 v = *((const f32x4*)x_in + i); v2u w; w.x = pg8::cvtpk_h(v[0], v[1]); w.y = pg8::cvtpk_h(v[2], v[3]); *((v2u*)XB + i) = w; }
         for (size_t i = gt; i < (size_t)M * 32; i += GT) { const int row = (int)(i >> 5), k = (int)(i & 31); float c, s; sincos_f32angle((float)positions[row] * args.inv[k], c, s);
             ROPE[(size_t)row * 64 + k] = c; ROPE[(size_t)row * 64 + 32 + k] = s; }
+        if (vcu == 0 && wave < DEPTH) {
+            const float* lv = args.in[4] + (size_t)wave * 256;
+            const float a1 = wave_sum(lv[lane] * lv[64 + lane]), a2 = wave_sum(lv[128 + lane] * lv[192 + lane]);
+            if (lane == 0) LAMV[wave] = expf(a1) - expf(a2) + args.lam_init[wave];
+        }
         for (size_t i = gt; i < (size_t)M * 2; i += GT) ST[i] = 0.f;
         {
             ALDS float* red = (ALDS float*)(lds + 131072);
@@ -707,7 +764,7 @@
     }
     grid.sync();
 
-#define ZERO_ST(buf_) do { int t_ = tid; asm volatile("" : "+v"(t_)); float* z_ = ST + (size_t)(buf_) * M * 2; for (int i_ = vcu * (NWAVES * 64) + t_; i_ < M * 2; i_ += G * NWAVES * 64) { z_[i_] = 0.f; asm volatile("" : "+v"(i_)); } } while (0)
+#define ZERO_ST(buf_) do { int t_ = wave * 64 + cur_lane(); asm volatile("" : "+v"(t_)); float* z_ = ST + (size_t)(buf_) * M * 2; for (int i_ = vcu * (NWAVES * 64) + t_; i_ < M * 2; i_ += G * NWAVES * 64) { z_[i_] = 0.f; asm volatile("" : "+v"(i_)); } } while (0)
     for (int l = 0; l < DEPTH; ++l) {
         unsigned char* wl = ws + WS_W + (size_t)l * WL_STRIDE;
         const float* lng = args.in[11]; const float* lnb = args.in[12];
@@ -715,49 +772,51 @@
           const float* cb = CSBW + (size_t)((l * 3 + 0) * 2) * CSBW_N;
           pg8::Gemm g{XB, (const bf16*)(wl + W1_OFF), M, 2 * FF, D}; pg8::StaticOrder S; S.init(M, 2 * FF, G, bx);
           pg8::EpiSwiGLU E{HB, FF, pg8::RowLN{(k == 0) ? nullptr : ST + (size_t)((k - 1) & 1) * M * 2, cb, cb + CSBW_N}};
-          for (int rep = 0; rep < REP_G1; ++rep) pg8::gemm_phase<pg8::EpiSwiGLU, pg8::StaticOrder, true, true>(lds, g, S, E); }
+          for (int rep = 0; rep < REP_G1; ++rep) pg8::gemm_phase<pg8::EpiSwiGLU, pg8::StaticOrder, true, true>(lds, g, S, E, wave); }
         GSYNC();
         { const int k = 3 * l;
           pg8::Gemm g{HB, (const bf16*)(wl + W2_OFF), M, D, FF}; pg8::StaticOrder S; S.init(M, D, G, bx);
+          for (int rep = 0; rep < REP_FOUT; ++rep) { pg8::EpiNull EN{ROPE}; pg8::gemm_phase<pg8::EpiNull, pg8::StaticOrder, true, true>(lds, g, S, EN, wave); }
+          for (int rep = 0; rep < REP_RES; ++rep) { pg8::EpiRes ED{x_in, (bf16*)out, ST, lng, lnb, out + (size_t)48 * 1024 * 1024, ALPHA, 0.5f}; pg8::gemm_phase<pg8::EpiRes, pg8::StaticOrder, true, true>(lds, g, S, ED, wave); }
           pg8::EpiRes E{x_in, XB, (k == 0) ? nullptr : ST + (size_t)((k - 1) & 1) * M * 2, lng + (size_t)(k > 0 ? k - 1 : 0) * D, lnb + (size_t)(k > 0 ? k - 1 : 0) * D, ST + (size_t)(k & 1) * M * 2, ALPHA, 0.5f};
-          pg8::gemm_phase<pg8::EpiRes, pg8::StaticOrder, true, true>(lds, g, S, E); }
+          pg8::gemm_phase<pg8::EpiRes, pg8::StaticOrder, true, true>(lds, g, S, E, wave); }
         GSYNC();
         { const int k = 3 * l + 1; ZERO_ST(k & 1);
           const float* cb = CSBW + (size_t)((l * 3 + 1) * 2) * CSBW_N;
           pg8::Gemm g{XB, (const bf16*)(wl + WIN_OFF), M, NIN, D}; pg8::StaticOrder S; S.init(M, NIN, G, bx);
           pg8::EpiQKV E{QKV, ROPE, QSCALE, pg8::RowLN{ST + (size_t)((k - 1) & 1) * M * 2, cb, cb + CSBW_N}};
-          pg8::gemm_phase<pg8::EpiQKV, pg8::StaticOrder, true, true>(lds, g, S, E); }
+          for (int rep = 0; rep < REP_G3; ++rep) pg8::gemm_phase<pg8::EpiQKV, pg8::StaticOrder, true, true>(lds, g, S, E, wave); }
         GSYNC();
         {
-            const float* lv = args.in[4] + (size_t)l * 256;
-            int la = lane; asm volatile("" : "+v"(la));
-            const float a1 = wave_sum(lv[la] * lv[64 + la]), a2 = wave_sum(lv[128 + la] * lv[192 + la]);
-            const float lam_init = args.lam_init[l], lam = expf(a1) - expf(a2) + lam_init;
+            const float lam_init = args.lam_init[l], lam = LAMV[l];
             const float* subg = args.in[5] + (size_t)l * 128; const float* sink = args.in[6] + (size_t)l * 8;
-            for (int rep = 0; rep < REP_ATT; ++rep) {
-            for (int u = vcu; u < 2048; u += G) att::diff_unit(lds, wave, lane, QKV, YM, u, lam, 1.0f - lam_init, subg);
-            for (int u = vcu; u < 2048; u += G) att::swa_unit(lds, wave, lane, QKV, YM, u, sink);
-            }
+            for (int rep = 0; rep < REP_DIFF; ++rep)
+            for (int u = vcu; u < 2048; u += G) att::diff_unit(lds, wave, cur_lane(), QKV, YM, u, lam, 1.0f - lam_init, subg);
+            for (int rep = 0; rep < REP_SWA; ++rep)
+            for (int u = vcu; u < 2048; u += G) att::swa_unit(lds, wave, cur_lane(), QKV, YM, u, sink);
         }
         GSYNC();
         { const int k = 3 * l + 1;
           pg8::Gemm g{YM, (const bf16*)(wl + WO_OFF), M, D, D}; pg8::StaticOrder S; S.init(M, D, G, bx);
+          for (int rep = 0; rep < REP_OPROJ; ++rep) { pg8::EpiNull EN{ROPE}; pg8::gemm_phase<pg8::EpiNull, pg8::StaticOrder, true, true>(lds, g, S, EN, wave); }
           pg8::EpiRes E{x_in, XB, ST + (size_t)((k - 1) & 1) * M * 2, lng + (size_t)(k - 1) * D, lnb + (size_t)(k - 1) * D, ST + (size_t)(k & 1) * M * 2, ALPHA, 1.0f};
-          pg8::gemm_phase<pg8::EpiRes, pg8::StaticOrder, true, true>(lds, g, S, E); }
+          pg8::gemm_phase<pg8::EpiRes, pg8::StaticOrder, true, true>(lds, g, S, E, wave); }
         GSYNC();
         { const int k = 3 * l + 2; ZERO_ST(k & 1);
           const float* cb = CSBW + (size_t)((l * 3 + 2) * 2) * CSBW_N;
           pg8::Gemm g{XB, (const bf16*)(wl + W3_OFF), M, 2 * FF, D}; pg8::StaticOrder S; S.init(M, 2 * FF, G, bx);
           pg8::EpiSwiGLU E{HB, FF, pg8::RowLN{ST + (size_t)((k - 1) & 1) * M * 2, cb, cb + CSBW_N}};
-          for (int rep = 0; rep < REP_G1; ++rep) pg8::gemm_phase<pg8::EpiSwiGLU, pg8::StaticOrder, true, true>(lds, g, S, E); }
+          for (int rep = 0; rep < REP_G1; ++rep) pg8::gemm_phase<pg8::EpiSwiGLU, pg8::StaticOrder, true, true>(lds, g, S, E, wave); }
         GSYNC();
         { const int k = 3 * l + 2;
           pg8::Gemm g{HB, (const bf16*)(wl + W4_OFF), M, D, FF}; pg8::StaticOrder S; S.init(M, D, G, bx);
+          for (int rep = 0; rep < REP_FOUT; ++rep) { pg8::EpiNull EN{ROPE}; pg8::gemm_phase<pg8::EpiNull, pg8::StaticOrder, true, true>(lds, g, S, EN, wave); }
+          for (int rep = 0; rep < REP_RES; ++rep) { pg8::EpiRes ED{x_in, (bf16*)out, ST, lng, lnb, out + (size_t)48 * 1024 * 1024, ALPHA, 0.5f}; pg8::gemm_phase<pg8::EpiRes, pg8::StaticOrder, true, true>(lds, g, S, ED, wave); }
           pg8::EpiRes E{x_in, XB, ST + (size_t)((k - 1) & 1) * M * 2, lng + (size_t)(k - 1) * D, lnb + (size_t)(k - 1) * D, ST + (size_t)(k & 1) * M * 2, ALPHA, 0.5f};
-          pg8::gemm_phase<pg8::EpiRes, pg8::StaticOrder, true, true>(lds, g, S, E); }
+          pg8::gemm_phase<pg8::EpiRes, pg8::StaticOrder, true, true>(lds, g, S, E, wave); }
         GSYNC();
     }
-    for (int m = gw; m < M; m += NGW) ln_row_h(XB + (size_t)m * D, args.in[11] + (size_t)11 * D, args.in[12] + (size_t)11 * D, out + (size_t)m * D, lane);
+    for (int m = gw; m < M; m += NGW) ln_row_h(XB + (size_t)m * D, args.in[11] + (size_t)11 * D, args.in[12] + (size_t)11 * D, out + (size_t)m * D, cur_lane());
 }
 
 extern "C" void kernel_launch(void* const* d_in, const int* in_sizes, int n_in, void* d_out, int out_size, void* d_ws, size_t ws_size, hipStream_t stream) {
```

After: 15.42 ms. Within noise of the previous version (-1.6%).
